# Kernel optimization log

Measured on AMD Instinct MI355X. Metric: run time of the kernel, lower is better.

## Reference

```python
"""Hybrid parallel-mixer backbone for a diffusion / flow-matching generator over latent tokens.

Inputs:
  x     (BATCH, SEQ, D_MODEL)      noisy latent tokens on a (SEQ // GRID_W) x GRID_W grid
  c     (BATCH, D_MODEL)           per-sample conditioning vector (timestep + pooled condition)
  ctx   (BATCH, CTX_LEN, D_MODEL)  context tokens, run as an un-noised prefix through the same layers
  c_ctx (D_MODEL,)                 learned constant modulation vector for context tokens
  plus per-layer parameters stacked on a leading DEPTH axis.
Output:
  (BATCH, SEQ, D_MODEL) latent stream after DEPTH layers.

Each layer: half-step SwiGLU -> parallel token mixing (HGRN2 | RWKV-7 | 2-D neighbourhood
attention | windowed GQA with sink) from one combined input projection, each branch projected to
D_MODEL, merged by per-channel sigmoid gates, one output projection -> half-step SwiGLU.
Every sub-layer is adaLN modulated (shift, scale, gate). Context tokens read only context tokens;
latent tokens read all context tokens and latent tokens.
"""
import jax
import jax.numpy as jnp
from jax import lax

D_MODEL = 2048
BATCH = 1
SEQ = 8192
DEPTH = 2

GRID_W = 64
CTX_LEN = 256
EPS = 1e-6
D_FF = 5632
N_MOD = 9
N_BRANCH = 4
BR_W = 512

HG_HEADS = 4
HG_DK = 128
HG_DV = 128
HG_CHUNK = 64

RW_HEADS = 8
RW_HD = 64
RW_W = RW_HEADS * RW_HD
RW_DECAY_LORA = 64
RW_AAA_LORA = 64
RW_GN_EPS = 64e-5

NA_HEADS = 8
NA_HD = 64
NA_WIN_R = 8
NA_WIN_C = 16

WA_HEADS = 8
WA_KV_HEADS = 2
WA_HD = 64
WA_WINDOW = 128
WA_BLOCK = 128
ROPE_BASE = 10000.0

HG_SPLIT = (HG_HEADS * HG_DK,) * 3 + (HG_HEADS * HG_DV,) * 2
RW_SPLIT = (RW_W,) * 4 + (RW_DECAY_LORA,) * 2 + (RW_AAA_LORA,) * 2
NA_SPLIT = (NA_HEADS * NA_HD,) * 3
WA_SPLIT = (WA_HEADS * WA_HD, WA_KV_HEADS * WA_HD, WA_KV_HEADS * WA_HD)
RW_COLS = sum(RW_SPLIT)
MIX_SPLIT = (sum(HG_SPLIT), RW_COLS, sum(NA_SPLIT), sum(WA_SPLIT), N_BRANCH * D_MODEL)
P_TOTAL = sum(MIX_SPLIT)


def split_cols(t, widths):
    out, start = [], 0
    for w in widths:
        out.append(t[..., start:start + w])
        start += w
    return out


def rmsnorm(x, g):
    x32 = x.astype(jnp.float32)
    y = x32 * lax.rsqrt(jnp.mean(x32 * x32, axis=-1, keepdims=True) + EPS)
    return (y * g.astype(jnp.float32)).astype(x.dtype)


def modulate(x, g, shift, scale):
    return rmsnorm(x, g) * (1.0 + scale[:, None]) + shift[:, None]


def swiglu_half(x, g, shift, scale, gate, wi, wo):
    a, b = split_cols(modulate(x, g, shift, scale) @ wi, (D_FF, D_FF))
    return x + 0.5 * gate[:, None] * ((jax.nn.silu(a) * b) @ wo)


def rope_half(t, pos):
    n = t.shape[-1] // 2
    inv = ROPE_BASE ** (-jnp.arange(n, dtype=jnp.float32) / n)
    ang = pos.astype(jnp.float32)[:, None] * inv[None, :]
    cos, sin = jnp.cos(ang)[None, :, None, :], jnp.sin(ang)[None, :, None, :]
    t32 = t.astype(jnp.float32)
    t1, t2 = t32[..., :n], t32[..., n:]
    return jnp.concatenate([t1 * cos - t2 * sin, t1 * sin + t2 * cos], -1).astype(t.dtype)


def axial_rope(t, rows, cols):
    h = t.shape[-1] // 2
    return jnp.concatenate([rope_half(t[..., :h], rows), rope_half(t[..., h:], cols)], -1)


def context_attention(qc, kc, vc, sink):
    L = kc.shape[1]
    s = jnp.einsum('blkgd,bmkd->bkglm', qc, kc).astype(jnp.float32)
    if sink is not None:
        s_sink = jnp.broadcast_to(sink.astype(jnp.float32)[None, :, :, None, None], s.shape[:-1] + (1,))
        s = jnp.concatenate([s, s_sink], -1)
    p = jax.nn.softmax(s, axis=-1)[..., :L].astype(vc.dtype)
    return jnp.einsum('bkglm,bmkd->blkgd', p, vc)


def gla_chunk_scan(S0, q, logf, k, v, reverse):
    if reverse:
        q, logf, k, v = [jnp.flip(t, axis=1) for t in (q, logf, k, v)]
    B, T, H, K = q.shape
    V = v.shape[-1]
    n = T // HG_CHUNK

    def to_chunks(t):
        return t.reshape(B, n, HG_CHUNK, H, t.shape[-1]).transpose(1, 0, 3, 2, 4)

    lower = jnp.tril(jnp.ones((HG_CHUNK, HG_CHUNK), dtype=bool))[:, :, None]

    def step(S, inp):
        qc, gc, kc, vc = inp
        b = jnp.cumsum(gc, axis=2)
        diff = b[:, :, :, None, :] - b[:, :, None, :, :]
        dec = jnp.exp(jnp.where(lower, diff, -jnp.inf))
        att = jnp.einsum('bhtk,bhsk,bhtsk->bhts', qc, kc, dec)
        o = jnp.einsum('bhts,bhsv->bhtv', att, vc) + jnp.einsum('bhtk,bhkv->bhtv', qc * jnp.exp(b), S)
        b_end = b[:, :, -1]
        S = jnp.exp(b_end)[..., None] * S + jnp.einsum('bhsk,bhsv->bhkv', kc * jnp.exp(b_end[:, :, None] - b), vc)
        return S, o

    S, o = lax.scan(step, S0, tuple(to_chunks(t) for t in (q, logf, k, v)))
    o = o.transpose(1, 0, 3, 2, 4).reshape(B, T, H, V)
    if reverse:
        o = jnp.flip(o, axis=1)
    return S, o


def hgrn2_branch(u, uc, lb_logits, layer, norm_w, need_ctx):
    lbs = []
    for d in range(2):
        cum = jnp.cumsum(jax.nn.softmax(lb_logits[d].astype(jnp.float32), axis=0), axis=0)
        lbs.append(cum[layer] - cum[0])

    def prep(t):
        B, T = t.shape[:2]
        q, f_fw, f_bw, i, g = split_cols(t.astype(jnp.float32), HG_SPLIT)
        heads = lambda a: a.reshape(B, T, HG_HEADS, -1)
        gates = []
        for fr, lb in ((f_fw, lbs[0]), (f_bw, lbs[1])):
            f = lb + (1.0 - lb) * jax.nn.sigmoid(fr)
            gates.append((heads(jnp.log(f)), heads(1.0 - f)))
        return heads(q), heads(i), g, gates

    def finish(o, g, dtype):
        B, T = g.shape[:2]
        o = rmsnorm(o, norm_w.reshape(HG_HEADS, HG_DV)).reshape(B, T, -1)
        return (o * jax.nn.silu(g)).astype(dtype)

    q_l, i_l, g_l, gates_l = prep(u)
    q_c, i_c, g_c, gates_c = prep(uc)
    S0 = jnp.zeros((u.shape[0], HG_HEADS, HG_DK, HG_DV), jnp.float32)
    outs_l, outs_c = [], []
    for d, reverse in enumerate((False, True)):
        S_c, o_c = gla_chunk_scan(S0, q_c, gates_c[d][0], gates_c[d][1], i_c, reverse)
        _, o_l = gla_chunk_scan(S_c, q_l, gates_l[d][0], gates_l[d][1], i_l, reverse)
        outs_l.append(o_l)
        outs_c.append(o_c)
    y = finish(outs_l[0] + outs_l[1], g_l, u.dtype)
    yc = finish(outs_c[0] + outs_c[1], g_c, uc.dtype) if need_ctx else None
    return y, yc


def token_shift(u, taps):
    up = jnp.pad(u, ((0, 0), (1, 1), (0, 0)))
    return taps[0] * up[:, :-2] + taps[1] * up[:, 1:-1] + taps[2] * up[:, 2:]


def rwkv7_prep(t, taps, w0, w2, a0, a2, k_k, k_a):
    B, T = t.shape[:2]
    t = token_shift(t, taps).astype(jnp.float32)
    r, k, v, g, wd_f, wd_b, ad_f, ad_b = split_cols(t, RW_SPLIT)
    heads = lambda a: a.reshape(B, T, RW_HEADS, RW_HD)
    kk = heads(k * k_k)
    kk = kk * lax.rsqrt(jnp.sum(kk * kk, axis=-1, keepdims=True) + EPS)
    dirs = []
    for d, (wd, ad) in enumerate(((wd_f, ad_f), (wd_b, ad_b))):
        log_w = -jax.nn.softplus(-(w0[d] + jnp.tanh(wd) @ w2[d])) - 0.5
        a = jax.nn.sigmoid(a0[d] + ad @ a2[d])
        k_d = k * (1.0 + (a - 1.0) * k_a)
        dirs.append((heads(jnp.exp(-jnp.exp(log_w))), heads(a) * kk, heads(k_d)))
    return heads(r), kk, heads(v), jax.nn.sigmoid(g), dirs


def rwkv7_scan(S0, r, decay, kk, akk, v, kd, reverse):
    def step(S, inp):
        r_t, w_t, kk_t, akk_t, v_t, k_t = inp
        sk = jnp.einsum('bhvk,bhk->bhv', S, kk_t)
        S = S * w_t[:, :, None, :] - sk[..., None] * akk_t[:, :, None, :] + v_t[..., None] * k_t[:, :, None, :]
        return S, jnp.einsum('bhvk,bhk->bhv', S, r_t)

    xs = tuple(jnp.swapaxes(t, 0, 1) for t in (r, decay, kk, akk, v, kd))
    S, o = lax.scan(step, S0, xs, reverse=reverse)
    return S, jnp.swapaxes(o, 0, 1)


def rwkv7_finish(o, prep, r_k, ln_w, ln_b, dtype):
    r, kk, v, g, dirs = prep
    B, T = g.shape[:2]
    mu = jnp.mean(o, axis=-1, keepdims=True)
    var = jnp.mean(jnp.square(o - mu), axis=-1, keepdims=True)
    o = (o - mu) * lax.rsqrt(var + RW_GN_EPS) * ln_w.reshape(RW_HEADS, RW_HD) + ln_b.reshape(RW_HEADS, RW_HD)
    kd_sum = dirs[0][2] + dirs[1][2]
    bonus = jnp.sum(r * kd_sum * r_k, axis=-1, keepdims=True) * v
    return ((o + bonus).reshape(B, T, -1) * g).astype(dtype)


def rwkv7_branch(u, uc, taps, w0, w2, a0, a2, k_k, k_a, r_k, ln_w, ln_b, need_ctx):
    p_l = rwkv7_prep(u, taps, w0, w2, a0, a2, k_k, k_a)
    p_c = rwkv7_prep(uc, taps, w0, w2, a0, a2, k_k, k_a)
    S0 = jnp.zeros((u.shape[0], RW_HEADS, RW_HD, RW_HD), jnp.float32)
    outs_l, outs_c = [], []
    for d, reverse in enumerate((False, True)):
        dec_c, akk_c, kd_c = p_c[4][d]
        dec_l, akk_l, kd_l = p_l[4][d]
        S_c, o_c = rwkv7_scan(S0, p_c[0], dec_c, p_c[1], akk_c, p_c[2], kd_c, reverse)
        _, o_l = rwkv7_scan(S_c, p_l[0], dec_l, p_l[1], akk_l, p_l[2], kd_l, reverse)
        outs_l.append(o_l)
        outs_c.append(o_c)
    y = rwkv7_finish(outs_l[0] + outs_l[1], p_l, r_k, ln_w, ln_b, u.dtype)
    yc = rwkv7_finish(outs_c[0] + outs_c[1], p_c, r_k, ln_w, ln_b, uc.dtype) if need_ctx else None
    return y, yc


def neighborhood_attention(q, k, v, kc, vc, rpb):
    B, T, H, d = q.shape
    rows = T // GRID_W
    wr = min(NA_WIN_R, rows)
    wc = NA_WIN_C
    qg = q.reshape(B, rows, GRID_W, H, d)
    kg = k.reshape(B, rows, GRID_W, H, d)
    vg = v.reshape(B, rows, GRID_W, H, d)
    col = jnp.arange(GRID_W)
    col_idx = jnp.clip(col - wc // 2, 0, GRID_W - wc)[:, None] + jnp.arange(wc)[None, :]
    col_bias_idx = col_idx - col[:, None] + (NA_WIN_C - 1)

    def one_row(i):
        rs = jnp.clip(i - wr // 2, 0, rows - wr)
        row_bias_idx = rs + jnp.arange(wr) - i + (NA_WIN_R - 1)
        kr = lax.dynamic_slice_in_dim(kg, rs, wr, axis=1)[:, :, col_idx]
        vr = lax.dynamic_slice_in_dim(vg, rs, wr, axis=1)[:, :, col_idx]
        qi = lax.dynamic_index_in_dim(qg, i, axis=1, keepdims=False)
        bias = rpb[:, row_bias_idx[:, None, None], col_bias_idx[None]]
        s_loc = jnp.einsum('bjhd,bajchd->bhjac', qi, kr) + bias.transpose(0, 2, 1, 3)[None]
        s_ctx = jnp.einsum('bjhd,blhd->bhjl', qi, kc)
        s = jnp.concatenate([s_loc.reshape(B, H, GRID_W, wr * wc), s_ctx], -1).astype(jnp.float32)
        p = jax.nn.softmax(s, axis=-1).astype(v.dtype)
        p_loc = p[..., :wr * wc].reshape(B, H, GRID_W, wr, wc)
        return jnp.einsum('bhjac,bajchd->bjhd', p_loc, vr) + jnp.einsum('bhjl,blhd->bjhd', p[..., wr * wc:], vc)

    out = lax.map(one_row, jnp.arange(rows))
    return out.transpose(1, 0, 2, 3, 4).reshape(B, T, H, d)


def na_branch(u, uc, qn, kn, rpb, need_ctx):
    def qkv(t):
        B, T = t.shape[:2]
        q, k, v = [a.reshape(B, T, NA_HEADS, NA_HD) for a in split_cols(t, NA_SPLIT)]
        return rmsnorm(q, qn) * NA_HD ** -0.5, rmsnorm(k, kn), v

    q, k, v = qkv(u)
    qc, kc, vc = qkv(uc)
    B, T = u.shape[:2]
    y = neighborhood_attention(q, k, v, kc, vc, rpb).reshape(B, T, -1)
    yc = context_attention(qc[:, :, :, None], kc, vc, None).reshape(B, uc.shape[1], -1) if need_ctx else None
    return y, yc


def window_attention(q, k, v, kc, vc, sink):
    B, T, Hkv, G, d = q.shape
    nb = T // WA_BLOCK
    qb = q.reshape(B, nb, WA_BLOCK, Hkv, G, d)

    def band(t):
        tp = jnp.pad(t, ((0, 0), (WA_BLOCK, WA_BLOCK), (0, 0), (0, 0))).reshape(B, nb + 2, WA_BLOCK, Hkv, d)
        return jnp.concatenate([tp[:, :-2], tp[:, 1:-1], tp[:, 2:]], axis=2)

    kb, vb = band(k), band(v)
    blk = jnp.arange(nb)[:, None, None] * WA_BLOCK
    qpos = blk + jnp.arange(WA_BLOCK)[None, :, None]
    kpos = blk - WA_BLOCK + jnp.arange(3 * WA_BLOCK)[None, None, :]
    valid = (jnp.abs(qpos - kpos) <= WA_WINDOW) & (kpos >= 0) & (kpos < T)
    s_loc = jnp.einsum('bnqkgd,bnskd->bnkgqs', qb, kb).astype(jnp.float32)
    s_loc = jnp.where(valid[None, :, None, None], s_loc, -jnp.inf)
    s_ctx = jnp.einsum('bnqkgd,blkd->bnkgql', qb, kc).astype(jnp.float32)
    s_sink = jnp.broadcast_to(sink.astype(jnp.float32)[None, None, :, :, None, None], s_loc.shape[:-1] + (1,))
    p = jax.nn.softmax(jnp.concatenate([s_loc, s_ctx, s_sink], -1), axis=-1).astype(v.dtype)
    n_loc = 3 * WA_BLOCK
    L = kc.shape[1]
    o = (jnp.einsum('bnkgqs,bnskd->bnqkgd', p[..., :n_loc], vb)
         + jnp.einsum('bnkgql,blkd->bnqkgd', p[..., n_loc:n_loc + L], vc))
    return o.reshape(B, T, Hkv, G, d)


def wa_branch(u, uc, qn, kn, sink, need_ctx):
    G = WA_HEADS // WA_KV_HEADS

    def qkv(t):
        B, T = t.shape[:2]
        q, k, v = split_cols(t, WA_SPLIT)
        q = rmsnorm(q.reshape(B, T, WA_HEADS, WA_HD), qn) * WA_HD ** -0.5
        k = rmsnorm(k.reshape(B, T, WA_KV_HEADS, WA_HD), kn)
        return q, k, v.reshape(B, T, WA_KV_HEADS, WA_HD)

    q, k, v = qkv(u)
    qc, kc, vc = qkv(uc)
    B, T = u.shape[:2]
    pos = jnp.arange(T)
    rows, cols = pos // GRID_W, pos % GRID_W
    q = axial_rope(q, rows, cols)
    k = axial_rope(k, rows, cols)
    sink_g = sink.reshape(WA_KV_HEADS, G)
    y = window_attention(q.reshape(B, T, WA_KV_HEADS, G, WA_HD), k, v, kc, vc, sink_g).reshape(B, T, -1)
    yc = None
    if need_ctx:
        L = uc.shape[1]
        yc = context_attention(qc.reshape(B, L, WA_KV_HEADS, G, WA_HD), kc, vc, sink_g).reshape(B, L, -1)
    return y, yc


def merge_branches(ys, gate_logits, w_branch, w_out):
    B, T = gate_logits.shape[:2]
    yb = jnp.stack(ys, axis=2)
    proj = jnp.einsum('btnw,nwd->btnd', yb, w_branch)
    gates = jax.nn.sigmoid(gate_logits.reshape(B, T, N_BRANCH, D_MODEL))
    return jnp.sum(gates * proj, axis=2) @ w_out


def token_mixing(p, pc, layer, hg_lb, hg_norm, rw_shift, rw_w0, rw_w2, rw_a0, rw_a2, rw_kk, rw_ka, rw_rk,
                 rw_ln_w, rw_ln_b, na_qn, na_kn, na_rpb, wa_qn, wa_kn, wa_sink, w_branch, w_out, need_ctx):
    hg, rw, na, wa, gl = split_cols(p, MIX_SPLIT)
    hg_c, rw_c, na_c, wa_c, gl_c = split_cols(pc, MIX_SPLIT)
    y_a, yc_a = hgrn2_branch(hg, hg_c, hg_lb, layer, hg_norm, need_ctx)
    y_b, yc_b = rwkv7_branch(rw, rw_c, rw_shift, rw_w0, rw_w2, rw_a0, rw_a2, rw_kk, rw_ka, rw_rk,
                             rw_ln_w, rw_ln_b, need_ctx)
    y_c, yc_c = na_branch(na, na_c, na_qn, na_kn, na_rpb, need_ctx)
    y_d, yc_d = wa_branch(wa, wa_c, wa_qn, wa_kn, wa_sink, need_ctx)
    y = merge_branches((y_a, y_b, y_c, y_d), gl, w_branch, w_out)
    yc = merge_branches((yc_a, yc_b, yc_c, yc_d), gl_c, w_branch, w_out) if need_ctx else None
    return y, yc


def setup_inputs(seed: int = 0) -> dict:
    key = jax.random.key(seed)
    ks = iter(jax.random.split(key, 40))
    nrm = lambda shape, s=1.0: s * jax.random.normal(next(ks), shape, jnp.float32)
    L, D = DEPTH, D_MODEL
    shift_base = jnp.array([0.25, 0.5, 0.25], dtype=jnp.float32)[None, :, None]
    return {
        'x': nrm((BATCH, SEQ, D)),
        'c': nrm((BATCH, D)),
        'ctx': nrm((BATCH, CTX_LEN, D)),
        'c_ctx': nrm((D,)),
        'ada_w': nrm((L, D, N_MOD * D), D ** -0.5),
        'ada_b': nrm((L, N_MOD * D), 0.02),
        'norm_ffn1': 1.0 + nrm((L, D), 0.1),
        'norm_mix': 1.0 + nrm((L, D), 0.1),
        'norm_ffn2': 1.0 + nrm((L, D), 0.1),
        'ffn1_wi': nrm((L, D, 2 * D_FF), D ** -0.5),
        'ffn1_wo': nrm((L, D_FF, D), D_FF ** -0.5),
        'ffn2_wi': nrm((L, D, 2 * D_FF), D ** -0.5),
        'ffn2_wo': nrm((L, D_FF, D), D_FF ** -0.5),
        'w_in': nrm((L, D, P_TOTAL), D ** -0.5),
        'hg_lb': nrm((2, L, HG_HEADS * HG_DK)),
        'hg_norm': 1.0 + nrm((L, HG_HEADS * HG_DV), 0.1),
        'rw_shift': shift_base + nrm((L, 3, RW_COLS), 0.05),
        'rw_w0': nrm((L, 2, RW_W), 0.5),
        'rw_w2': nrm((L, 2, RW_DECAY_LORA, RW_W), RW_DECAY_LORA ** -0.5),
        'rw_a0': nrm((L, 2, RW_W), 0.5),
        'rw_a2': nrm((L, 2, RW_AAA_LORA, RW_W), RW_AAA_LORA ** -0.5),
        'rw_kk': 0.85 + nrm((L, RW_W), 0.05),
        'rw_ka': 1.0 + nrm((L, RW_W), 0.05),
        'rw_rk': nrm((L, RW_HEADS, RW_HD), 0.1),
        'rw_ln_w': 1.0 + nrm((L, RW_W), 0.1),
        'rw_ln_b': nrm((L, RW_W), 0.02),
        'na_qn': 1.0 + nrm((L, NA_HD), 0.1),
        'na_kn': 1.0 + nrm((L, NA_HD), 0.1),
        'na_rpb': nrm((L, NA_HEADS, 2 * NA_WIN_R - 1, 2 * NA_WIN_C - 1), 0.1),
        'wa_qn': 1.0 + nrm((L, WA_HD), 0.1),
        'wa_kn': 1.0 + nrm((L, WA_HD), 0.1),
        'wa_sink': nrm((L, WA_HEADS)),
        'w_branch': nrm((L, N_BRANCH, BR_W, D), BR_W ** -0.5),
        'w_out': nrm((L, D, D), D ** -0.5),
    }


def reference(x, c, ctx, c_ctx, ada_w, ada_b, norm_ffn1, norm_mix, norm_ffn2, ffn1_wi, ffn1_wo, ffn2_wi,
              ffn2_wo, w_in, hg_lb, hg_norm, rw_shift, rw_w0, rw_w2, rw_a0, rw_a2, rw_kk, rw_ka, rw_rk,
              rw_ln_w, rw_ln_b, na_qn, na_kn, na_rpb, wa_qn, wa_kn, wa_sink, w_branch, w_out):
    xc = ctx
    mod_splits = (D_MODEL,) * N_MOD
    for l in range(DEPTH):
        need_ctx = l < DEPTH - 1
        m = split_cols(jax.nn.silu(c) @ ada_w[l] + ada_b[l], mod_splits)
        mc = split_cols((jax.nn.silu(c_ctx) @ ada_w[l] + ada_b[l])[None], mod_splits)
        x = swiglu_half(x, norm_ffn1[l], m[0], m[1], m[2], ffn1_wi[l], ffn1_wo[l])
        xc = swiglu_half(xc, norm_ffn1[l], mc[0], mc[1], mc[2], ffn1_wi[l], ffn1_wo[l])
        p = modulate(x, norm_mix[l], m[3], m[4]) @ w_in[l]
        pc = modulate(xc, norm_mix[l], mc[3], mc[4]) @ w_in[l]
        y, yc = token_mixing(p, pc, l, hg_lb, hg_norm[l], rw_shift[l], rw_w0[l], rw_w2[l], rw_a0[l], rw_a2[l],
                             rw_kk[l], rw_ka[l], rw_rk[l], rw_ln_w[l], rw_ln_b[l], na_qn[l], na_kn[l], na_rpb[l],
                             wa_qn[l], wa_kn[l], wa_sink[l], w_branch[l], w_out[l], need_ctx)
        x = x + m[5][:, None] * y
        x = swiglu_half(x, norm_ffn2[l], m[6], m[7], m[8], ffn2_wi[l], ffn2_wo[l])
        if need_ctx:
            xc = xc + mc[5][:, None] * yc
            xc = swiglu_half(xc, norm_ffn2[l], mc[6], mc[7], mc[8], ffn2_wi[l], ffn2_wo[l])
    return x
```

## Files before the change

### kernel.hip

```cpp
#include <hip/hip_runtime.h>
#include <cstdio>
#include <cstdint>

#ifndef PROBE_MODE
#define PROBE_MODE 0
#endif
#ifndef MK_ONE_LAUNCH
#define MK_ONE_LAUNCH 1
#endif

#define LAS __attribute__((address_space(3)))
#define GAS __attribute__((address_space(1)))
typedef unsigned short bf16_t;
typedef short bf16x8 __attribute__((ext_vector_type(8)));
typedef float f32x4 __attribute__((ext_vector_type(4)));
typedef float f32x2 __attribute__((ext_vector_type(2)));
typedef unsigned u32x4 __attribute__((ext_vector_type(4)));
typedef unsigned u32x2 __attribute__((ext_vector_type(2)));

constexpr int D = 2048, SEQ = 8192, CTX = 256, MT = SEQ + CTX, DEPTH = 2, DFF = 5632, NMOD = 9, MODW = NMOD * D;
constexpr int GRID_W = 64;
constexpr int PTOT = 15360, P32W = 4864, PAW = 2304, GLW = 8192;
constexpr int HG_OFF = 0, RW_OFF = 2560, RWC = 2304;
constexpr int NCH = MT / 64;
constexpr int NWAVES = 8, NT = 512;
constexpr float EPS = 1e-6f, RW_GN_EPS = 64e-5f;

constexpr size_t MiB = 1u << 20;
constexpr size_t OFF_CTL = 0, CTL_BYTES = 1 * MiB;
constexpr size_t OFF_W2T = 512 * 1024;
constexpr size_t OFF_MOD = 1 * MiB;
constexpr size_t OFF_MODP = 2 * MiB;
constexpr size_t OFF_WI1 = 11 * MiB, OFF_WO1 = 55 * MiB, OFF_WIN = 77 * MiB, OFF_WBR = 137 * MiB, OFF_WOUT = 145 * MiB, OFF_WI2 = 153 * MiB, OFF_WO2 = 197 * MiB;
constexpr size_t OFF_X = 219 * MiB;
constexpr size_t OFF_H = 285 * MiB;
constexpr size_t OFF_G = 318 * MiB;
constexpr size_t OFF_P32 = 409 * MiB;
constexpr size_t OFF_PA = 566 * MiB;
constexpr size_t OFF_GL = 604 * MiB;
constexpr size_t OFF_HGL = 736 * MiB;
constexpr size_t OFF_HGD = 802 * MiB;
constexpr size_t OFF_SCN = 803 * MiB;
constexpr size_t OFF_VV = 968 * MiB;
constexpr size_t OFF_GS = 985 * MiB;
constexpr size_t OFF_RO = 1002 * MiB;
constexpr size_t OFF_YB = 1035 * MiB;
constexpr size_t OFF_VTN = 1068 * MiB;
constexpr size_t OFF_VTW = 1077 * MiB;
constexpr size_t OFF_PB = 1080 * MiB;
constexpr size_t OFF_MREF = OFF_PB + 65536;
constexpr size_t OFF_SPT = 1081 * MiB;
constexpr size_t OFF_BON = 1114 * MiB;
constexpr size_t OFF_RO2 = 1115 * MiB;
constexpr size_t OFF_KTN = OFF_MODP;
constexpr size_t OFF_KTW = 1148 * MiB;
constexpr size_t WS_END = 1151 * MiB;
constexpr int RW_NCK = MT / 16;
constexpr size_t OFF_RWMG = OFF_G, RWMG_REC = 8192 + 2048;
constexpr size_t OFF_RWH = OFF_SCN, RWH_REC = 16384;
static_assert(16 * (size_t)RW_NCK * RWMG_REC <= 91 * MiB && 16 * (size_t)RW_NCK * RWH_REC <= 165 * MiB, "rwkv chunk records fit their regions");
constexpr int KSPLIT = 32;

constexpr int LDS_BYTES = 147456;
constexpr int RING_BYTES = 131072;
constexpr int MISC_OFF = RING_BYTES + 320;

__device__ __forceinline__ float bf2f(unsigned b) { return __uint_as_float(b << 16); }
__device__ __forceinline__ unsigned f2bf(float f) { unsigned u = __float_as_uint(f); return (u + 0x7fffu + ((u >> 16) & 1u)) >> 16; }
__device__ __forceinline__ unsigned pk2(float lo, float hi) { return f2bf(lo) | (f2bf(hi) << 16); }
__device__ __forceinline__ float wave_sum(float v) {
#pragma unroll
    for (int o = 1; o < 64; o <<= 1) v += __shfl_xor(v, o);
    return v;
}
__device__ __forceinline__ float wave_max(float v) {
#pragma unroll
    for (int o = 1; o < 64; o <<= 1) v = fmaxf(v, __shfl_xor(v, o));
    return v;
}
__device__ __forceinline__ float sigmoidf_(float x) { return 1.0f / (1.0f + expf(-x)); }
__device__ __forceinline__ float siluf_(float x) { return x / (1.0f + expf(-x)); }
typedef float f32x16 __attribute__((ext_vector_type(16)));
#define MFMA32(a, b, c) __builtin_amdgcn_mfma_f32_32x32x16_bf16((a), (b), (c), 0, 0, 0)
#define KOFF(reg) (((reg) & 3) + 8 * ((reg) >> 2))
#define MFMA16(a, b, c) __builtin_amdgcn_mfma_f32_16x16x32_bf16((a), (b), (c), 0, 0, 0)
#define LDS_WAIT() asm volatile("s_waitcnt lgkmcnt(0)" ::: "memory")

__device__ __forceinline__ int seq_row(int d, int j) { return d == 0 ? (j < CTX ? SEQ + j : j - CTX) : (MT - 1 - j); }
__device__ __forceinline__ int row_seq(int d, int r) { return d == 0 ? (r >= SEQ ? r - SEQ : r + CTX) : (MT - 1 - r); }

#define XB_TMO      128
#define XB_XCNT(j)  (256  + 64 * (j))
#define XB_XSUB(j)  (1280 + 64 * (j))
#define XB_XGEN(j)  (2304 + 64 * (j))
#define XB_TOP      3328
#define XB_TOPGEN   3392
#define XCD_BAR_WORDS 3456
#define XB_SPIN_CAP (1u << 18)
__device__ __forceinline__ unsigned xb_ld(unsigned* p)              { return __hip_atomic_load(p, __ATOMIC_RELAXED, __HIP_MEMORY_SCOPE_AGENT); }
__device__ __forceinline__ unsigned xb_add(unsigned* p, unsigned v) { return __hip_atomic_fetch_add(p, v, __ATOMIC_RELAXED, __HIP_MEMORY_SCOPE_AGENT); }
__device__ __forceinline__ unsigned xb_xcc_id() { return (unsigned)__builtin_amdgcn_s_getreg((3 << 11) | 20) & 0xFu; }
#define XB_SPIN(cond, bar) do { unsigned _sp = 0; while (cond) { __builtin_amdgcn_s_sleep(1); \
    if ((++_sp & 255u) == 0u) { if (xb_ld(&(bar)[XB_TMO])) break; if (_sp > XB_SPIN_CAP) { atomicAdd(&(bar)[XB_TMO], 1u); break; } } } } while (0)
struct XcdBarrier { unsigned* bar; unsigned x; volatile LAS unsigned* st; };
__device__ __forceinline__ XcdBarrier xcd_barrier_post(unsigned* bar, volatile LAS unsigned* st) {
    XcdBarrier b; b.bar = bar; b.x = xb_xcc_id(); b.st = st;
    if (threadIdx.x == 0) (void)xb_add(&bar[XB_XCNT(b.x)], 1u);
    return b;
}
__device__ __forceinline__ void xcd_barrier_complete(unsigned* bar, unsigned x, unsigned& nloc, unsigned& nx) {
    const unsigned G = gridDim.x * gridDim.y * gridDim.z;
    unsigned sum, cnt, mine, sp = 0u;
    for (;;) {
        sum = 0u; cnt = 0u; mine = 0u;
#pragma unroll
        for (unsigned j = 0; j < 16; ++j) { const unsigned c = xb_ld(&bar[XB_XCNT(j)]); sum += c; cnt += (c > 0u) ? 1u : 0u; mine = (j == x) ? c : mine; }
        if (sum == G) break;
        __builtin_amdgcn_s_sleep(1);
        if ((++sp & 255u) == 0u) { if (xb_ld(&bar[XB_TMO])) break; if (sp > XB_SPIN_CAP) { atomicAdd(&bar[XB_TMO], 1u); break; } }
    }
    nloc = mine > 0u ? mine : 1u; nx = cnt > 0u ? cnt : 1u;
}
__device__ __forceinline__ void xcd_barrier(const XcdBarrier& b) {
    asm volatile("s_waitcnt vmcnt(0)" ::: "memory");
    __syncthreads();
    if (threadIdx.x == 0) {
        unsigned* bar = b.bar;
        __builtin_amdgcn_s_waitcnt(0);
        unsigned nloc = b.st[0], nx = b.st[1];
        if (nloc == 0u) { xcd_barrier_complete(bar, b.x, nloc, nx); b.st[0] = nloc; b.st[1] = nx; }
        const unsigned old = xb_add(&bar[XB_XSUB(b.x)], 1u);
        const unsigned gen = old / nloc;
        if (old + 1u == (gen + 1u) * nloc) {
            __builtin_amdgcn_fence(__ATOMIC_RELEASE, "agent");
            asm volatile("s_waitcnt vmcnt(0)" ::: "memory");
            const unsigned og = xb_add(&bar[XB_TOP], 1u);
            const unsigned tg = og / nx;
            if (og + 1u == (tg + 1u) * nx) xb_add(&bar[XB_TOPGEN], 1u);
            else XB_SPIN(xb_ld(&bar[XB_TOPGEN]) == tg, bar);
            __builtin_amdgcn_fence(__ATOMIC_ACQUIRE, "agent");
            xb_add(&bar[XB_XGEN(b.x)], 1u);
            asm volatile("s_waitcnt vmcnt(0)" ::: "memory");
        } else {
            XB_SPIN(xb_ld(&bar[XB_XGEN(b.x)]) == gen, bar);
            __builtin_amdgcn_fence(__ATOMIC_ACQUIRE, "agent");
            asm volatile("s_waitcnt vmcnt(0)" ::: "memory");
        }
    }
    __syncthreads();
}

namespace pg8 {
constexpr int BM = 256, BK = 64, HALF = 128, HTB = HALF * BK * 2, STAGE_BYTES = 8 * HTB, NXCD = 8, WGM = 8;
__host__ __device__ __forceinline__ int lds_byte(int r, int c) { const int st = (r >> 4) * 2 + (c >> 5), rr = r & 15, cc = c & 31, ob = rr * 64 + cc * 2; return st * 1024 + (ob ^ (((ob >> 9) & 1) << 5)); }
__host__ __device__ __forceinline__ void stage_rc(int b, int& R, int& C) { const int st = b / 1024, sb = b % 1024, swz = sb ^ (((sb >> 9) & 1) << 5); R = (st >> 1) * 16 + swz / 64; C = (st & 1) * 32 + (swz % 64) / 2; }
__host__ __device__ __forceinline__ int perm32(int rho) { const int n = rho >> 4, i = rho & 15; return 8 * (i >> 2) + 4 * n + (i & 3); }
struct Unit { int pm, pn, ks; };
struct Gemm { const bf16_t* A; const bf16_t* Bt; size_t a_gstride; size_t a_kgs; int a_div, b_mod, b_gcol, pad; };
__device__ __forceinline__ Gemm mkgemm(const bf16_t* A, const bf16_t* Bt) { Gemm g; g.A = A; g.Bt = Bt; g.a_gstride = 0; g.a_kgs = 0; g.a_div = 1 << 20; g.b_mod = 1 << 20; g.b_gcol = 0; g.pad = 0; return g; }
struct StaticOrder {
    int nM, nN, nwg, G, c;
    __host__ __device__ void init(int M, int N, int G_, int c_) { nM = M / BM; nN = N / BM; nwg = nM * nN; G = G_; c = c_; }
    __host__ __device__ bool next(int i, Unit& u) const {
        const long L = (long)i * G + c; if (L >= nwg) return false;
        int wgid = (int)L; { const int q = nwg / NXCD, r = nwg % NXCD, xcd = wgid % NXCD, off = wgid / NXCD; wgid = (xcd < r ? xcd * (q + 1) : r * (q + 1) + (xcd - r) * q) + off; }
        const int nig = WGM * nN, gid = wgid / nig, fm = gid * WGM, gsz = (nM - fm) < WGM ? (nM - fm) : WGM;
        u.pm = fm + ((wgid % nig) % gsz); u.pn = (wgid % nig) / gsz; u.ks = 0; return true;
    }
};
struct SplitOrder {
    int pm, nN, KS, G, c;
    __host__ __device__ bool next(int i, Unit& u) const { const int L = i * G + c; if (L >= nN * KS) return false; u.pm = pm; u.pn = L / KS; u.ks = L % KS; return true; }
};
__device__ __forceinline__ unsigned cvt_pk_bf16(float lo, float hi) { unsigned r; asm volatile("v_cvt_pk_bf16_f32 %0, %1, %2" : "=v"(r) : "v"(lo), "v"(hi)); return r; }

template <class Epi, bool ALIGN_EPI, bool SP2, class Sched, int KE, int LDA, int LDB, int KSS, int AGRP = 0>
__device__ __forceinline__ void gemm_phase(LAS unsigned char* lds, const Gemm g, const Sched& S, const Epi& E, const int tid) {
    const int wid = __builtin_amdgcn_readfirstlane(tid >> 6), lane = tid & 63, wr = wid >> 2, wc = wid & 3, fr = lane & 15, fq = lane >> 4;
    constexpr int nt = KE / BK;
    static_assert(!Epi::MIDK || SP2, "the mid-K hook sits in the SP2 loop only");
    unsigned voffA[2], voffB[2];
#pragma unroll
    for (int i = 0; i < 2; ++i) { int R, C; stage_rc(tid * 16 + i * 8192, R, C); const int Rb = Epi::PERM ? ((R & ~31) + perm32(R & 31)) : R;
        voffA[i] = (unsigned)(R * LDA + C) * 2u; voffB[i] = (unsigned)(Rb * LDB + C) * 2u; }
    const size_t kstep = (size_t)(BK * 2);
    constexpr size_t hstepA = (size_t)HALF * LDA * 2, hstepB = (size_t)HALF * LDB * 2;
    const unsigned ldsw = (unsigned)wid * 1024u;
    const int aoff = lds_byte(wr * 64 + fr, fq * 8), boff = lds_byte(wc * 32 + fr, fq * 8);
#define PG8_SA(b, h) (((b) * 2 + (h)) * HTB)
#define PG8_SB(b, h) ((4 + (b) * 2 + (h)) * HTB)
#define PG8_STAGE(bufoff, gbase, voff) do { _Pragma("unroll") for (int _i = 0; _i < 2; ++_i) \
        __builtin_amdgcn_global_load_lds((const unsigned*)((const char*)(gbase) + (voff)[_i]), (LAS unsigned*)(lds + (bufoff) + ldsw + _i * 8192), 16, 0, 0); } while (0)
#define PG8_LDA(dst, b, h) do { _Pragma("unroll") for (int m = 0; m < 4; ++m) _Pragma("unroll") for (int k = 0; k < 2; ++k) dst[m][k] = *(const LAS bf16x8*)(lds + PG8_SA(b, h) + aoff + m * 2048 + k * 1024); } while (0)
#define PG8_LDB(dst, b, h) do { _Pragma("unroll") for (int n = 0; n < 2; ++n) _Pragma("unroll") for (int k = 0; k < 2; ++k) dst[n][k] = *(const LAS bf16x8*)(lds + PG8_SB(b, h) + boff + n * 2048 + k * 1024); } while (0)
#define PG8_MMA(ai, bj, At, Bt) do { __builtin_amdgcn_s_setprio(1); _Pragma("unroll") for (int m = 0; m < 4; ++m) _Pragma("unroll") for (int n = 0; n < 2; ++n) _Pragma("unroll") for (int k = 0; k < 2; ++k) \
        acc[ai][bj][m][n] = __builtin_amdgcn_mfma_f32_16x16x32_bf16(Bt[n][k], At[m][k], acc[ai][bj][m][n], 0, 0, 0); __builtin_amdgcn_s_setprio(0); } while (0)
#define PG8_WAIT_V(n) asm volatile("s_waitcnt vmcnt(" #n ")" ::: "memory")
#define PG8_WAIT_L(n) asm volatile("s_waitcnt lgkmcnt(" #n ")" ::: "memory")
#define PG8_BAR __builtin_amdgcn_s_barrier()
#define PG8_SCHED __builtin_amdgcn_sched_barrier(0)
#define PG8_ABASE(u) ((const char*)g.A + ((size_t)((u).pn / g.a_div) * g.a_gstride) * 2 + (size_t)(u).pm * 2 * hstepA + (size_t)(u).ks * KSS * 2)
#define PG8_BBASE(u) ((const char*)g.Bt + (size_t)((u).pn % g.b_mod) * 2 * hstepB + ((size_t)((u).pn / g.b_mod) * g.b_gcol + (size_t)(u).ks * KSS) * 2)
#define PG8_AT(tt) (AGRP ? (size_t)((tt) / (AGRP ? AGRP : 1)) * g.a_kgs + (size_t)((tt) % (AGRP ? AGRP : 1)) * kstep : (size_t)(tt) * kstep)
    Unit cur, nxt; int ui = 0;
    if (!S.next(0, cur)) return;
    f32x4 acc[2][2][4][2];
#pragma unroll
    for (int a = 0; a < 2; ++a)
#pragma unroll
        for (int b = 0; b < 2; ++b)
#pragma unroll
            for (int m = 0; m < 4; ++m)
#pragma unroll
                for (int n = 0; n < 2; ++n) acc[a][b][m][n] = (f32x4){0.f, 0.f, 0.f, 0.f};
    bf16x8 At[4][2], B0[2][2], B1[2][2];
    const char* cA = PG8_ABASE(cur); const char* cB = PG8_BBASE(cur);
    if constexpr (SP2) {
        PG8_STAGE(PG8_SB(0, 0), cB, voffB); PG8_STAGE(PG8_SB(0, 1), cB + hstepB, voffB); PG8_STAGE(PG8_SA(0, 0), cA, voffA); PG8_STAGE(PG8_SA(0, 1), cA + hstepA, voffA);
        if (wr == 1) PG8_BAR;
        PG8_WAIT_V(2); PG8_BAR;
        PG8_STAGE(PG8_SB(1, 0), cB + kstep, voffB); PG8_STAGE(PG8_SA(1, 0), cA + kstep, voffA); PG8_STAGE(PG8_SB(1, 1), cB + hstepB + kstep, voffB);
        PG8_WAIT_V(6); PG8_BAR;
    } else {
        PG8_STAGE(PG8_SB(0, 0), cB, voffB); PG8_STAGE(PG8_SA(0, 0), cA, voffA); PG8_STAGE(PG8_SB(0, 1), cB + hstepB, voffB); PG8_STAGE(PG8_SA(0, 1), cA + hstepA, voffA);
        if (wr == 1) PG8_BAR;
        PG8_WAIT_V(4); PG8_BAR;
        PG8_STAGE(PG8_SB(1, 0), cB + kstep, voffB); PG8_STAGE(PG8_SA(1, 0), cA + kstep, voffA); PG8_STAGE(PG8_SB(1, 1), cB + hstepB + kstep, voffB);
        PG8_WAIT_V(6); PG8_BAR;
    }
    for (;;) {
        const bool has_next = S.next(ui + 1, nxt);
        const char* nA = has_next ? PG8_ABASE(nxt) : cA; const char* nB = has_next ? PG8_BBASE(nxt) : cB;
#pragma unroll 1
        for (int t = 0; t < nt; t += 2) {
            const bool last = (t == nt - 2);
            const char* a1 = cA + PG8_AT(t + 1);
            const char* a2 = last ? nA : cA + PG8_AT(t + 2); const char* b2 = last ? nB : cB + (size_t)(t + 2) * kstep;
            const char* a3 = last ? nA + kstep : cA + PG8_AT(t + 3); const char* b3 = b2 + kstep;
            if constexpr (SP2) {
            PG8_LDB(B0, 0, 0); PG8_LDB(B1, 0, 1); PG8_SCHED; PG8_LDA(At, 0, 0); PG8_STAGE(PG8_SA(1, 1), a1 + hstepA, voffA);
            PG8_WAIT_V(8); PG8_WAIT_L(0); PG8_BAR;
            if constexpr (Epi::MIDK) { if (t > 0 && (t % (AGRP ? AGRP : 1)) == 0) { int fr3 = fr, fq3 = fq; asm volatile("" : "+v"(fr3), "+v"(fq3)); E.mid(acc, cur, t / (AGRP ? AGRP : 1), wr, wc, fr3, fq3); } }
            PG8_MMA(0, 0, At, B0); PG8_MMA(0, 1, At, B1); PG8_BAR; PG8_SCHED;
            PG8_LDA(At, 0, 1); PG8_STAGE(PG8_SB(0, 0), b2, voffB); PG8_STAGE(PG8_SB(0, 1), b2 + hstepB, voffB); PG8_STAGE(PG8_SA(0, 0), a2, voffA);
            PG8_WAIT_V(8); PG8_WAIT_L(0); PG8_BAR; PG8_MMA(1, 0, At, B0); PG8_MMA(1, 1, At, B1); PG8_BAR; PG8_SCHED;
            PG8_LDB(B0, 1, 0); PG8_LDB(B1, 1, 1); PG8_SCHED; PG8_LDA(At, 1, 0); PG8_STAGE(PG8_SA(0, 1), a2 + hstepA, voffA);
            PG8_WAIT_V(8); PG8_WAIT_L(0); PG8_BAR; PG8_MMA(0, 0, At, B0); PG8_MMA(0, 1, At, B1); PG8_BAR; PG8_SCHED;
            PG8_LDA(At, 1, 1); PG8_STAGE(PG8_SB(1, 0), b3, voffB); PG8_STAGE(PG8_SB(1, 1), b3 + hstepB, voffB); PG8_STAGE(PG8_SA(1, 0), a3, voffA);
            PG8_WAIT_V(8); PG8_WAIT_L(0); PG8_BAR; PG8_MMA(1, 0, At, B0); PG8_MMA(1, 1, At, B1); PG8_BAR; PG8_SCHED;
            } else {
            PG8_LDB(B0, 0, 0); PG8_SCHED; PG8_LDA(At, 0, 0); PG8_STAGE(PG8_SA(1, 1), a1 + hstepA, voffA);
            PG8_WAIT_L(8); PG8_BAR; PG8_WAIT_L(0); PG8_MMA(0, 0, At, B0); PG8_BAR; PG8_SCHED;
            PG8_LDB(B1, 0, 1); PG8_STAGE(PG8_SB(0, 0), b2, voffB);
            PG8_BAR; PG8_WAIT_L(0); PG8_MMA(0, 1, At, B1); PG8_BAR;
            PG8_LDA(At, 0, 1); PG8_STAGE(PG8_SA(0, 0), a2, voffA);
            PG8_BAR; PG8_WAIT_L(0); PG8_MMA(1, 0, At, B0); PG8_BAR; PG8_SCHED;
            PG8_STAGE(PG8_SB(0, 1), b2 + hstepB, voffB);
            PG8_WAIT_V(6); PG8_BAR; PG8_MMA(1, 1, At, B1); PG8_BAR;
            PG8_LDB(B0, 1, 0); PG8_SCHED; PG8_LDA(At, 1, 0); PG8_STAGE(PG8_SA(0, 1), a2 + hstepA, voffA);
            PG8_WAIT_L(8); PG8_BAR; PG8_WAIT_L(0); PG8_MMA(0, 0, At, B0); PG8_BAR; PG8_SCHED;
            PG8_LDB(B1, 1, 1); PG8_STAGE(PG8_SB(1, 0), b3, voffB);
            PG8_BAR; PG8_WAIT_L(0); PG8_MMA(0, 1, At, B1); PG8_BAR;
            PG8_LDA(At, 1, 1); PG8_STAGE(PG8_SA(1, 0), a3, voffA);
            PG8_BAR; PG8_WAIT_L(0); PG8_MMA(1, 0, At, B0); PG8_BAR; PG8_SCHED;
            PG8_STAGE(PG8_SB(1, 1), b3 + hstepB, voffB);
            PG8_WAIT_V(6); PG8_BAR; PG8_MMA(1, 1, At, B1); PG8_BAR;
            }
        }
        if constexpr (ALIGN_EPI) { if (wr == 0) PG8_BAR; }
        { int fr2 = fr, fq2 = fq; asm volatile("" : "+v"(fr2), "+v"(fq2));
          E(acc, cur, wr, wc, fr2, fq2); }
        if (!has_next) break;
#pragma unroll
        for (int a = 0; a < 2; ++a)
#pragma unroll
            for (int b = 0; b < 2; ++b)
#pragma unroll
                for (int m = 0; m < 4; ++m)
#pragma unroll
                    for (int n = 0; n < 2; ++n) acc[a][b][m][n] = (f32x4){0.f, 0.f, 0.f, 0.f};
        cur = nxt; cA = nA; cB = nB; ++ui;
        if constexpr (ALIGN_EPI) { if (wr == 1) PG8_BAR; }
    }
    PG8_WAIT_V(0);
    if constexpr (!ALIGN_EPI) { if (wr == 0) PG8_BAR; }
    PG8_BAR;
#undef PG8_SA
#undef PG8_SB
#undef PG8_STAGE
#undef PG8_LDA
#undef PG8_LDB
#undef PG8_MMA
#undef PG8_WAIT_V
#undef PG8_WAIT_L
#undef PG8_BAR
#undef PG8_SCHED
#undef PG8_ABASE
#undef PG8_BBASE
#undef PG8_AT
}

struct EpiSwiGLU {
    static constexpr bool PERM = true, MIDK = false;
    bf16_t* O;
    __device__ __forceinline__ void operator()(const f32x4 (&acc)[2][2][4][2], const Unit& u, int wr, int wc, int fr, int fq) const {
        const int row0 = u.pm * BM + wr * 64 + fr, col0 = u.pn * HALF + wc * 32 + 8 * fq;
#pragma unroll
        for (int ai = 0; ai < 2; ++ai)
#pragma unroll
            for (int m = 0; m < 4; ++m) {
                bf16_t* rowp = O + (size_t)(row0 + ai * HALF + m * 16) * DFF + col0;
                float o[8];
#pragma unroll
                for (int n = 0; n < 2; ++n)
#pragma unroll
                    for (int j = 0; j < 4; ++j) { const float a = acc[ai][0][m][n][j], b = acc[ai][1][m][n][j]; o[n * 4 + j] = a / (1.0f + __expf(-a)) * b; }
                u32x4 w; w.x = cvt_pk_bf16(o[0], o[1]); w.y = cvt_pk_bf16(o[2], o[3]); w.z = cvt_pk_bf16(o[4], o[5]); w.w = cvt_pk_bf16(o[6], o[7]);
                *(u32x4*)rowp = w;
            }
    }
};
template <bool HALFGATE> struct EpiResid {
    static constexpr bool PERM = false, MIDK = false;
    float* X; const float* gate_lat; const float* gate_ctx; float* out; const float* base;
    __device__ __forceinline__ void operator()(const f32x4 (&acc)[2][2][4][2], const Unit& u, int wr, int wc, int fr, int fq) const {
        const int row0 = u.pm * BM + wr * 64 + fr, col0 = u.pn * BM + wc * 32 + 4 * fq;
        const float* gp = (u.pm * BM >= SEQ) ? gate_ctx : gate_lat;
#pragma unroll
        for (int bj = 0; bj < 2; ++bj)
#pragma unroll
            for (int n = 0; n < 2; ++n) {
                const f32x4 gv = *(const f32x4*)(gp + col0 + bj * HALF + n * 16) * (HALFGATE ? 0.5f : 1.0f);
#pragma unroll
                for (int ai = 0; ai < 2; ++ai)
#pragma unroll
                    for (int m = 0; m < 4; ++m) {
                        const int row = row0 + ai * HALF + m * 16;
                        float* p = X + (size_t)row * D + col0 + bj * HALF + n * 16;
                        const f32x4 v = *(const f32x4*)(base + (size_t)row * D + col0 + bj * HALF + n * 16) + gv * acc[ai][bj][m][n];
                        *(f32x4*)p = v;
                        if (out != nullptr && row < SEQ) *(f32x4*)(out + (size_t)row * D + col0 + bj * HALF + n * 16) = v;
                    }
            }
    }
};
template <bool HALFGATE> struct EpiPart {
    static constexpr bool PERM = false, MIDK = false;
    float* PART; const float* gate_ctx;
    __device__ __forceinline__ void operator()(const f32x4 (&acc)[2][2][4][2], const Unit& u, int wr, int wc, int fr, int fq) const {
        const int row0 = wr * 64 + fr, col0 = u.pn * BM + wc * 32 + 4 * fq;
        f32x4 gv[2][2];
#pragma unroll
        for (int bj = 0; bj < 2; ++bj)
#pragma unroll
            for (int n = 0; n < 2; ++n) gv[bj][n] = *(const f32x4*)(gate_ctx + col0 + bj * HALF + n * 16) * (HALFGATE ? 0.5f : 1.0f);
#pragma unroll
        for (int ai = 0; ai < 2; ++ai)
#pragma unroll
            for (int m = 0; m < 4; ++m) {
                float* rowp = PART + ((size_t)u.ks * BM + row0 + ai * HALF + m * 16) * D + col0;
#pragma unroll
                for (int bj = 0; bj < 2; ++bj)
#pragma unroll
                    for (int n = 0; n < 2; ++n) *(f32x4*)(rowp + bj * HALF + n * 16) = gv[bj][n] * acc[ai][bj][m][n];
            }
    }
};
struct EpiWin {
    static constexpr bool PERM = true, MIDK = false;
    float* P32; bf16_t* PA; bf16_t* GL; long pn_off;
    __device__ __forceinline__ void operator()(const f32x4 (&acc)[2][2][4][2], const Unit& u0, int wr, int wc, int fr, int fq) const {
        Unit u; u.pm = u0.pm; u.pn = u0.pn + (int)pn_off;
        const int row0 = u.pm * BM + wr * 64 + fr, cin = wc * 32 + 8 * fq;
        if (u.pn < 19) {
#pragma unroll
            for (int ai = 0; ai < 2; ++ai)
#pragma unroll
                for (int m = 0; m < 4; ++m) { float* rowp = P32 + (size_t)(row0 + ai * HALF + m * 16) * P32W + u.pn * BM + cin;
#pragma unroll
                    for (int bj = 0; bj < 2; ++bj) { *(f32x4*)(rowp + bj * HALF) = acc[ai][bj][m][0]; *(f32x4*)(rowp + bj * HALF + 4) = acc[ai][bj][m][1]; } }
        } else {
            bf16_t* base; int ld, colt;
            if (u.pn < 28) { base = PA; ld = PAW; colt = (u.pn - 19) * BM; } else { base = GL; ld = GLW; colt = (u.pn - 28) * BM; }
#pragma unroll
            for (int ai = 0; ai < 2; ++ai)
#pragma unroll
                for (int m = 0; m < 4; ++m) { bf16_t* rowp = base + (size_t)(row0 + ai * HALF + m * 16) * ld + colt + cin;
#pragma unroll
                    for (int bj = 0; bj < 2; ++bj) { const f32x4 v0 = acc[ai][bj][m][0], v1 = acc[ai][bj][m][1];
                        u32x4 w; w.x = cvt_pk_bf16(v0[0], v0[1]); w.y = cvt_pk_bf16(v0[2], v0[3]); w.z = cvt_pk_bf16(v1[0], v1[1]); w.w = cvt_pk_bf16(v1[2], v1[3]);
                        *(u32x4*)(rowp + bj * HALF) = w; } }
        }
    }
};
struct EpiMerge {
    static constexpr bool PERM = true, MIDK = false;
    const bf16_t* GL; bf16_t* PROJ;
    __device__ __forceinline__ void operator()(const f32x4 (&acc)[2][2][4][2], const Unit& u, int wr, int wc, int fr, int fq) const {
        const int row0 = u.pm * BM + wr * 64 + fr, col0 = u.pn * BM + wc * 32 + 8 * fq;
#pragma unroll
        for (int ai = 0; ai < 2; ++ai)
#pragma unroll
            for (int m = 0; m < 4; ++m) { const size_t ro = (size_t)(row0 + ai * HALF + m * 16) * GLW + col0;
#pragma unroll
                for (int bj = 0; bj < 2; ++bj) {
                    const u32x4 gw = *(const u32x4*)(GL + ro + bj * HALF);
                    const f32x4 v0 = acc[ai][bj][m][0], v1 = acc[ai][bj][m][1];
                    float o[8];
                    o[0] = v0[0] / (1.0f + __expf(-bf2f(gw.x & 0xffffu))); o[1] = v0[1] / (1.0f + __expf(-bf2f(gw.x >> 16)));
                    o[2] = v0[2] / (1.0f + __expf(-bf2f(gw.y & 0xffffu))); o[3] = v0[3] / (1.0f + __expf(-bf2f(gw.y >> 16)));
                    o[4] = v1[0] / (1.0f + __expf(-bf2f(gw.z & 0xffffu))); o[5] = v1[1] / (1.0f + __expf(-bf2f(gw.z >> 16)));
                    o[6] = v1[2] / (1.0f + __expf(-bf2f(gw.w & 0xffffu))); o[7] = v1[3] / (1.0f + __expf(-bf2f(gw.w >> 16)));
                    u32x4 w; w.x = cvt_pk_bf16(o[0], o[1]); w.y = cvt_pk_bf16(o[2], o[3]); w.z = cvt_pk_bf16(o[4], o[5]); w.w = cvt_pk_bf16(o[6], o[7]);
                    *(u32x4*)(PROJ + ro + bj * HALF) = w; } }
    }
};
struct EpiMergeF {
    static constexpr bool PERM = true, MIDK = true;
    const bf16_t* GL; bf16_t* MG;
    __device__ __forceinline__ void mid(f32x4 (&acc)[2][2][4][2], const Unit& u, int g, int wr, int wc, int fr, int fq) const {
        const int row0 = u.pm * BM + wr * 64 + fr, col0 = u.pn * BM + wc * 32 + 8 * fq;
#pragma unroll
        for (int ai = 0; ai < 2; ++ai)
#pragma unroll
            for (int m = 0; m < 4; ++m) { const bf16_t* gp = GL + (size_t)(row0 + ai * HALF + m * 16) * GLW + (size_t)(g - 1) * D + col0;
#pragma unroll
                for (int bj = 0; bj < 2; ++bj) {
                    const u32x4 ga = *(const u32x4*)(gp + bj * HALF), gb = *(const u32x4*)(gp + D + bj * HALF);
                    const unsigned wa[4] = {ga.x, ga.y, ga.z, ga.w}, wb[4] = {gb.x, gb.y, gb.z, gb.w};
#pragma unroll
                    for (int j = 0; j < 4; ++j) {
                        const float r0 = (1.0f + __expf(-bf2f(wb[j] & 0xffffu))) * __builtin_amdgcn_rcpf(1.0f + __expf(-bf2f(wa[j] & 0xffffu)));
                        const float r1 = (1.0f + __expf(-bf2f(wb[j] >> 16))) * __builtin_amdgcn_rcpf(1.0f + __expf(-bf2f(wa[j] >> 16)));
                        acc[ai][bj][m][j >> 1][(j & 1) * 2] *= r0; acc[ai][bj][m][j >> 1][(j & 1) * 2 + 1] *= r1;
                    }
                }
            }
    }
    __device__ __forceinline__ void operator()(const f32x4 (&acc)[2][2][4][2], const Unit& u, int wr, int wc, int fr, int fq) const {
        const int row0 = u.pm * BM + wr * 64 + fr, col0 = u.pn * BM + wc * 32 + 8 * fq;
#pragma unroll
        for (int ai = 0; ai < 2; ++ai)
#pragma unroll
            for (int m = 0; m < 4; ++m) { const int row = row0 + ai * HALF + m * 16;
#pragma unroll
                for (int bj = 0; bj < 2; ++bj) {
                    const u32x4 gw = *(const u32x4*)(GL + (size_t)row * GLW + 3 * D + col0 + bj * HALF);
                    const unsigned wg[4] = {gw.x, gw.y, gw.z, gw.w};
                    float o[8];
#pragma unroll
                    for (int j = 0; j < 4; ++j) {
                        o[2 * j] = acc[ai][bj][m][j >> 1][(j & 1) * 2] * __builtin_amdgcn_rcpf(1.0f + __expf(-bf2f(wg[j] & 0xffffu)));
                        o[2 * j + 1] = acc[ai][bj][m][j >> 1][(j & 1) * 2 + 1] * __builtin_amdgcn_rcpf(1.0f + __expf(-bf2f(wg[j] >> 16)));
                    }
                    u32x4 w; w.x = cvt_pk_bf16(o[0], o[1]); w.y = cvt_pk_bf16(o[2], o[3]); w.z = cvt_pk_bf16(o[4], o[5]); w.w = cvt_pk_bf16(o[6], o[7]);
                    *(u32x4*)(MG + (size_t)row * D + col0 + bj * HALF) = w; } }
    }
};
}

enum { I_X = 0, I_C, I_CTX, I_CCTX, I_ADAW, I_ADAB, I_NF1, I_NMIX, I_NF2, I_F1WI, I_F1WO, I_F2WI, I_F2WO, I_WIN, I_HGLB, I_HGNORM, I_RWSHIFT, I_RWW0, I_RWW2, I_RWA0, I_RWA2,
       I_RWKK, I_RWKA, I_RWRK, I_RWLNW, I_RWLNB, I_NAQN, I_NAKN, I_NARPB, I_WAQN, I_WAKN, I_WASINK, I_WBR, I_WOUT, N_IN };
struct Args { const float* in[N_IN]; float* out; unsigned char* ws; int ph_lo, ph_hi; };
struct Ctx {
    LAS unsigned char* lds;
    int tid, lane, wave, bid, G;
    const Args __attribute__((address_space(4)))* ka; float* out; unsigned char* ws;
};
#define WSP(T, off) ((T*)(C.ws + (off)))
__device__ __forceinline__ void relaunder(Ctx& C) {
    int t = C.tid, b = C.bid, g = C.G;
    asm volatile("" : "+v"(t), "+v"(b), "+v"(g));
    C.tid = t; C.lane = t & 63; C.wave = __builtin_amdgcn_readfirstlane(t >> 6); C.bid = __builtin_amdgcn_readfirstlane(b); C.G = __builtin_amdgcn_readfirstlane(g);
}

__device__ __forceinline__ void transpose_item(const float* W, int K, int N, bf16_t* WT, int mode, LAS float* scr, int item, int lane, int ldw = 0, int coff = 0) {
    if (ldw == 0) ldw = K;
    const int nblk = N / 32, kb = item / nblk, nb = item % nblk, k0 = 64 * kb, n0 = 32 * nb;
    int drow0 = n0;
    if (mode == 1) { const int half = n0 / DFF, j0 = n0 % DFF; drow0 = 256 * (j0 / 128) + 128 * half + (j0 % 128); }
    { const int kr = lane >> 3, n4 = lane & 7;
      f32x4 v[8];
#pragma unroll
      for (int i = 0; i < 8; ++i) v[i] = *(const f32x4*)(W + (size_t)(k0 + 8 * i + kr) * N + n0 + 4 * n4);
#pragma unroll
      for (int i = 0; i < 8; ++i)
#pragma unroll
          for (int j = 0; j < 4; ++j) scr[(8 * i + kr) * 33 + 4 * n4 + j] = v[i][j]; }
    LDS_WAIT(); asm volatile("" ::: "memory");
    const int c = lane & 7;
#pragma unroll
    for (int j = 0; j < 4; ++j) { const int n = (lane >> 3) + 8 * j; const LAS float* s = scr + (8 * c) * 33 + n;
        u32x4 o; o.x = pk2(s[0 * 33], s[1 * 33]); o.y = pk2(s[2 * 33], s[3 * 33]); o.z = pk2(s[4 * 33], s[5 * 33]); o.w = pk2(s[6 * 33], s[7 * 33]);
        *(u32x4*)(WT + (size_t)(drow0 + n) * ldw + coff + k0 + 8 * c) = o; }
    LDS_WAIT(); asm volatile("" ::: "memory");
}
constexpr int CV_WI = (D / 64) * (2 * DFF / 32), CV_WO = (DFF / 64) * (D / 32), CV_IN = (D / 64) * (PTOT / 32), CV_BR = (512 / 64) * (D / 32), CV_OUT = (D / 64) * (D / 32);
constexpr int CV_O_WI1 = 0, CV_O_WI2 = CV_WI, CV_O_WO1 = 2 * CV_WI, CV_O_WO2 = CV_O_WO1 + CV_WO, CV_O_IN = CV_O_WO2 + CV_WO, CV_O_BR = CV_O_IN + CV_IN, CV_O_OUT = CV_O_BR + 4 * CV_BR, CV_N = CV_O_OUT + CV_OUT;
constexpr int CV_Q_WI1 = 68 * 8 * 16, CV_Q_IN = 84 * 8 * 16, CV_Q_WI2 = 84 * 8 * 16;
static_assert(CV_Q_WI1 <= CV_WI && CV_Q_IN <= CV_IN && CV_Q_WI2 <= CV_WI, "quotas");
__device__ __forceinline__ void phase_convert(Ctx& C, int l, int mask, int b0, int nbk, int it_lo = 0, int it_hi = CV_N) {
    LAS float* scr = (LAS float*)(C.lds + C.wave * 16384);
    const int gw = b0 * NWAVES + C.wave, NGW = nbk * NWAVES;
    constexpr int I_WI = (D / 64) * (2 * DFF / 32), I_WO = (DFF / 64) * (D / 32), I_IN = (D / 64) * (PTOT / 32), I_BR = (512 / 64) * (D / 32), I_OUT = (D / 64) * (D / 32);
    constexpr int NITEMS = 2 * I_WI + 2 * I_WO + I_IN + 4 * I_BR + I_OUT;
    static_assert(NITEMS == CV_N && I_WI == CV_WI && I_WO == CV_WO && I_IN == CV_IN && I_BR == CV_BR, "item enumeration");
    for (int it = it_lo + gw; it < it_hi; it += NGW) {
        int r = it;
        if (r < I_WI) { if (mask & 1) transpose_item(C.ka->in[I_F1WI] + (size_t)l * D * 2 * DFF, D, 2 * DFF, WSP(bf16_t, OFF_WI1), 1, scr, r, C.lane); continue; } r -= I_WI;
        if (r < I_WI) { if (mask & 2) transpose_item(C.ka->in[I_F2WI] + (size_t)l * D * 2 * DFF, D, 2 * DFF, WSP(bf16_t, OFF_WI2), 1, scr, r, C.lane); continue; } r -= I_WI;
        if (r < I_WO) { if (mask & 4) transpose_item(C.ka->in[I_F1WO] + (size_t)l * DFF * D, DFF, D, WSP(bf16_t, OFF_WO1), 0, scr, r, C.lane); continue; } r -= I_WO;
        if (r < I_WO) { if (mask & 8) transpose_item(C.ka->in[I_F2WO] + (size_t)l * DFF * D, DFF, D, WSP(bf16_t, OFF_WO2), 0, scr, r, C.lane); continue; } r -= I_WO;
        if (r < I_IN) { if (mask & 16) transpose_item(C.ka->in[I_WIN] + (size_t)l * D * PTOT, D, PTOT, WSP(bf16_t, OFF_WIN), 0, scr, r, C.lane); continue; } r -= I_IN;
        if (r < 4 * I_BR) { const int g = r / I_BR; if (mask & 32) transpose_item(C.ka->in[I_WBR] + ((size_t)l * 4 + g) * 512 * D, 512, D, WSP(bf16_t, OFF_WBR), 0, scr, r % I_BR, C.lane, 4 * 512, g * 512); continue; } r -= 4 * I_BR;
        if (mask & 64) transpose_item(C.ka->in[I_WOUT] + (size_t)l * D * D, D, D, WSP(bf16_t, OFF_WOUT), 0, scr, r, C.lane);
    }
    if (!(mask & 64)) return;
    bf16_t* W2T = WSP(bf16_t, OFF_W2T);
    for (int idx = b0 * NT + C.tid; idx < 2 * 2 * 512 * 8; idx += nbk * NT) {
        const int k8 = idx & 7, col = (idx >> 3) & 511, m = (idx >> 12) & 1, d = idx >> 13;
        const float* src = (m == 0 ? C.ka->in[I_RWW2] : C.ka->in[I_RWA2]) + ((size_t)(l * 2 + d) * 64 + 8 * k8) * 512 + col;
        u32x4 w; w.x = pk2(src[0], src[512]); w.y = pk2(src[1024], src[1536]); w.z = pk2(src[2048], src[2560]); w.w = pk2(src[3072], src[3584]);
        *(u32x4*)(W2T + ((size_t)((d * 2 + m) * 512 + col) * 64 + 8 * k8)) = w;
    }
}

__device__ __forceinline__ void phase_ada_partial(Ctx& C) {
    float* modp = WSP(float, OFF_MODP);
    for (int u = C.bid; u < DEPTH * 9 * KSPLIT; u += C.G) {
        const int l = u / (9 * KSPLIT), rem = u % (9 * KSPLIT), cg = rem / KSPLIT, ks = rem % KSPLIT;
        const int col = cg * 2048 + C.tid * 4;
        const float* W = C.ka->in[I_ADAW] + (size_t)l * D * MODW;
        f32x4 a0 = {0.f, 0.f, 0.f, 0.f}, a1 = {0.f, 0.f, 0.f, 0.f};
#pragma unroll 16
        for (int i = ks * 64; i < ks * 64 + 64; ++i) {
            const float c0 = C.ka->in[I_C][i], c1 = C.ka->in[I_CCTX][i];
            const float s0 = siluf_(c0), s1 = siluf_(c1);
            const f32x4 w = *(const f32x4*)(W + (size_t)i * MODW + col);
            a0 += w * s0; a1 += w * s1;
        }
        *(f32x4*)(modp + ((size_t)(l * KSPLIT + ks) * 2 + 0) * MODW + col) = a0;
        *(f32x4*)(modp + ((size_t)(l * KSPLIT + ks) * 2 + 1) * MODW + col) = a1;
    }
}
__device__ __forceinline__ void phase_ada_reduce(Ctx& C) {
    const float* modp = WSP(float, OFF_MODP); float* mod = WSP(float, OFF_MOD);
    for (int e = C.bid * NT + C.tid; e < DEPTH * 2 * MODW; e += C.G * NT) {
        const int l = e / (2 * MODW), s = (e / MODW) % 2, j = e % MODW;
        float a = C.ka->in[I_ADAB][(size_t)l * MODW + j];
        for (int ks = 0; ks < KSPLIT; ++ks) a += modp[((size_t)(l * KSPLIT + ks) * 2 + s) * MODW + j];
        mod[e] = a;
    }
}
__device__ __forceinline__ const float* mod_ptr(Ctx& C, int l, int s, int idx) { return WSP(float, OFF_MOD) + ((size_t)(l * 2 + s) * NMOD + idx) * D; }

__device__ __forceinline__ void phase_norm(Ctx& C, int l, const float* gw  , int shift_idx, int nparts, int rows, int src) {
    const int gwv = C.bid * NWAVES + C.wave, NGW = C.G * NWAVES;
    float* X = WSP(float, OFF_X); bf16_t* H = WSP(bf16_t, OFF_H); const float* PART = WSP(float, OFF_P32);
    for (int r = gwv; r < rows; r += NGW) {
        const int s = r >= SEQ ? 1 : 0;
        const float* sh = mod_ptr(C, l, s, shift_idx); const float* sc = mod_ptr(C, l, s, shift_idx + 1);
        f32x4* xr = (f32x4*)(X + (size_t)r * D) + C.lane;
        const f32x4* xin = (src == 0 || (src == 2 && s == 0)) ? (const f32x4*)xr : (s == 0 ? (const f32x4*)(C.ka->in[I_X] + (size_t)r * D) + C.lane : (const f32x4*)(C.ka->in[I_CTX] + (size_t)(r - SEQ) * D) + C.lane);
        f32x4 v[8]; float ss = 0.f;
#pragma unroll
        for (int j = 0; j < 8; ++j) v[j] = xin[64 * j];
        if (s == 1 && nparts > 0) {
            for (int ks = 0; ks < nparts; ++ks) {
                const f32x4* pr = (const f32x4*)(PART + ((size_t)ks * 256 + (r - SEQ)) * D) + C.lane;
#pragma unroll
                for (int j = 0; j < 8; ++j) v[j] += pr[64 * j];
            }
#pragma unroll
            for (int j = 0; j < 8; ++j) xr[64 * j] = v[j];
        }
#pragma unroll
        for (int j = 0; j < 8; ++j) ss += (v[j].x * v[j].x + v[j].y * v[j].y) + (v[j].z * v[j].z + v[j].w * v[j].w);
        const float rstd = rsqrtf(wave_sum(ss) * (1.0f / D) + EPS);
        u32x2* o8 = (u32x2*)(H + (size_t)r * D) + C.lane;
#pragma unroll
        for (int j = 0; j < 8; ++j) {
            const int c = (64 * j + C.lane) * 4;
            const f32x4 g4 = *(const f32x4*)(gw + c), s4 = *(const f32x4*)(sc + c), h4 = *(const f32x4*)(sh + c);
            const f32x4 y = (v[j] * rstd) * g4 * (s4 + 1.0f) + h4;
            u32x2 w; w.x = pk2(y.x, y.y); w.y = pk2(y.z, y.w); o8[64 * j] = w;
        }
    }
}

__device__ __forceinline__ float xrow_sum(float x) {
    auto s = __builtin_amdgcn_permlane16_swap(__float_as_uint(x), __float_as_uint(x), false, false);
    x = __uint_as_float(s[0]) + __uint_as_float(s[1]);
    auto t = __builtin_amdgcn_permlane32_swap(__float_as_uint(x), __float_as_uint(x), false, false);
    return __uint_as_float(t[0]) + __uint_as_float(t[1]);
}
template <int CTRL> __device__ __forceinline__ float dppf(float x) { return __builtin_bit_cast(float, __builtin_amdgcn_mov_dpp(__builtin_bit_cast(int, x), CTRL, 0xf, 0xf, true)); }
__device__ __forceinline__ float row16_sum(float x) { x += dppf<0xB1>(x); x += dppf<0x4E>(x); x += dppf<0x124>(x); x += dppf<0x128>(x); return x; }
__device__ __forceinline__ float wave_sum_fast(float x) { return xrow_sum(row16_sum(x)); }
#define WAVE_LDS_FENCE() asm volatile("s_waitcnt lgkmcnt(0)" ::: "memory")
__device__ __forceinline__ void phase_rw_prep(Ctx& C, int l, int b0, int nb) {
    constexpr int TB = 16;
    const float* P = WSP(float, OFF_P32); float* VV = WSP(float, OFF_VV); float* GS = WSP(float, OFF_GS); float* RO = WSP(float, OFF_RO); float* BON = WSP(float, OFF_BON);
    LAS float* lin = (LAS float*)C.lds;
    LAS unsigned char* wl = C.lds + 16384 + C.wave * 14592;
    LAS unsigned char* RA = wl; LAS float* MAT = (LAS float*)(wl + 10496);
    const float* taps = C.ka->in[I_RWSHIFT] + (size_t)l * 3 * RWC;
    const int c = C.tid, h = c >> 6, e = c & 63, lane = C.lane;
    const float kkw = C.ka->in[I_RWKK][l * 512 + c], kaw = C.ka->in[I_RWKA][l * 512 + c], rkw = C.ka->in[I_RWRK][l * 512 + c];
    for (int unit = b0; unit < 2 * RW_NCK; unit += nb) {
        const int d = unit & 1, sq_ = RW_NCK - 1 - (unit >> 1), grp = d == 0 ? (sq_ + RW_NCK - 16) % RW_NCK : RW_NCK - 1 - sq_;
        const int r0 = grp * TB;
        const bool hp0 = (r0 != 0 && r0 != SEQ), hnl = (r0 + TB != SEQ && r0 + TB != MT);
        __syncthreads();
        { int c_ = C.tid; asm volatile("" : "+v"(c_)); const int c = c_;
        if (c < 128) {
            const int col = 2048 + (c < 64 ? d * 64 + c : 128 + d * 64 + (c - 64));
            const float t0 = taps[col], t1 = taps[RWC + col], t2 = taps[2 * RWC + col];
            const float* pc = P + (size_t)r0 * P32W + RW_OFF + col;
            float prev = hp0 ? pc[-(long)P32W] : 0.f, cur = pc[0];
#pragma unroll
            for (int t = 0; t < TB; ++t) {
                const float nxt = (t + 1 < TB || hnl) ? pc[(size_t)(t + 1) * P32W] : 0.f;
                const float v = t0 * prev + t1 * cur + t2 * nxt;
                *(LAS bf16_t*)((LAS unsigned char*)lin + ((c >> 6) * 16 + t) * 144 + 2 * (c & 63)) = (bf16_t)f2bf(c < 64 ? 1.0f - 2.0f * __builtin_amdgcn_rcpf(1.0f + __expf(2.0f * v)) : v);
                prev = cur; cur = nxt;
            }
        }
        if (d == 0) {
            const int col = 3 * 512 + c;
            const float t0 = taps[col], t1 = taps[RWC + col], t2 = taps[2 * RWC + col];
            const float* pc = P + (size_t)r0 * P32W + RW_OFF + col;
            float prev = hp0 ? pc[-(long)P32W] : 0.f, cur = pc[0];
#pragma unroll
            for (int t = 0; t < TB; ++t) {
                const float nxt = (t + 1 < TB || hnl) ? pc[(size_t)(t + 1) * P32W] : 0.f;
                const float v = t0 * prev + t1 * cur + t2 * nxt;
                GS[(size_t)(r0 + t) * 512 + c] = __builtin_amdgcn_rcpf(1.0f + __expf(-v));
                prev = cur; cur = nxt;
            }
        }
        }
        __syncthreads();
        {
            int ln_ = C.lane; asm volatile("" : "+v"(ln_));
            const int lane = ln_, e = ln_, c = h * 64 + ln_;
            float xr[TB], xk[TB], xv[TB], kkn[TB];
#pragma unroll
            for (int q = 0; q < 3; ++q) {
                const int col = q * 512 + c;
                const float t0 = taps[col], t1 = taps[RWC + col], t2 = taps[2 * RWC + col];
                const float* pc = P + (size_t)r0 * P32W + RW_OFF + col;
                float prev = hp0 ? pc[-(long)P32W] : 0.f, cur = pc[0];
#pragma unroll
                for (int t = 0; t < TB; ++t) {
                    const float nxt = (t + 1 < TB || hnl) ? pc[(size_t)(t + 1) * P32W] : 0.f;
                    const float v = t0 * prev + t1 * cur + t2 * nxt;
                    if (q == 0) xr[t] = v; else if (q == 1) xk[t] = v; else { xv[t] = v; if (d == 0) VV[(size_t)(r0 + t) * 512 + c] = v; }
                    prev = cur; cur = nxt;
                }
            }
#pragma unroll
            for (int t = 0; t < TB; ++t) { const float kk0 = xk[t] * kkw; kkn[t] = kk0 * rsqrtf(wave_sum_fast(kk0 * kk0) + EPS); }
            __builtin_amdgcn_sched_barrier(0);
            float At[TB], Rt[TB], Vs[TB];
            unsigned Btp[TB / 2], Ktp[TB / 2];
            float gam;
            {
                float z[TB], az[TB];
                {
                    const bf16_t* W2T = WSP(bf16_t, OFF_W2T);
                    LAS float* ZB = (LAS float*)RA;
                    const int tl = lane & 15, q4 = lane >> 4;
#pragma unroll
                    for (int m = 0; m < 2; ++m) {
                        bf16x8 af[2];
#pragma unroll
                        for (int s2 = 0; s2 < 2; ++s2) af[s2] = *(const LAS bf16x8*)((LAS unsigned char*)lin + (m * 16 + tl) * 144 + s2 * 64 + q4 * 16);
#pragma unroll
                        for (int nt4 = 0; nt4 < 4; ++nt4) {
                            const bf16_t* bp = W2T + ((size_t)((d * 2 + m) * 512 + h * 64 + 16 * nt4 + tl) * 64 + 8 * q4);
                            f32x4 a4 = {0.f, 0.f, 0.f, 0.f};
#pragma unroll
                            for (int s2 = 0; s2 < 2; ++s2) a4 = MFMA16(af[s2], *(const bf16x8*)(bp + 32 * s2), a4);
#pragma unroll
                            for (int reg = 0; reg < 4; ++reg) ZB[(m * 16 + 4 * q4 + reg) * 64 + 16 * nt4 + tl] = a4[reg];
                        }
                    }
                    WAVE_LDS_FENCE();
                    const float zb = C.ka->in[I_RWW0][(l * 2 + d) * 512 + c], ab = C.ka->in[I_RWA0][(l * 2 + d) * 512 + c];
#pragma unroll
                    for (int t = 0; t < TB; ++t) { z[t] = zb + ZB[t * 64 + e]; az[t] = ab + ZB[(16 + t) * 64 + e]; }
                    WAVE_LDS_FENCE();
                }
                float g = 1.0f, btp = 0.f, ktp = 0.f;
#pragma unroll
                for (int i = 0; i < TB; ++i) {
                    const int t = d ? TB - 1 - i : i;
                    const float y = -z[t]; const float sp = fmaxf(y, 0.f) + __logf(1.0f + __expf(-fabsf(y)));
                    const float decay = __expf(-__expf(-sp - 0.5f));
                    const float a = __builtin_amdgcn_rcpf(1.0f + __expf(-az[t]));
                    const float kd = xk[t] * (1.0f + (a - 1.0f) * kaw);
                    { const float bsum = wave_sum_fast(xr[t] * kd * rkw);
                      if (lane == 0) BON[((size_t)d * MT + r0 + t) * 8 + h] = bsum; }
                    const float gm1 = g; g *= decay; const float ig = __builtin_amdgcn_rcpf(g);
                    const float at = -kkn[t] * gm1, bt = a * kkn[t] * ig, kt = kd * ig, rt = xr[t] * g;
                    At[i] = at; Rt[i] = rt; Vs[i] = xv[t];
                    *(LAS bf16_t*)(RA + 0 * 2304 + i * 144 + 2 * e) = (bf16_t)pg8::cvt_pk_bf16(at, at); *(LAS bf16_t*)(RA + 1 * 2304 + i * 144 + 2 * e) = (bf16_t)pg8::cvt_pk_bf16(bt, bt);
                    *(LAS bf16_t*)(RA + 2 * 2304 + i * 144 + 2 * e) = (bf16_t)pg8::cvt_pk_bf16(kt, kt); *(LAS bf16_t*)(RA + 3 * 2304 + i * 144 + 2 * e) = (bf16_t)pg8::cvt_pk_bf16(rt, rt);
                    if (i & 1) { Btp[i >> 1] = pg8::cvt_pk_bf16(btp, bt); Ktp[i >> 1] = pg8::cvt_pk_bf16(ktp, kt); } else { btp = bt; ktp = kt; }
                }
                gam = g;
            }
            __builtin_amdgcn_sched_barrier(0);
            WAVE_LDS_FENCE();
            {
                const int jl = lane & 15, q = lane >> 4;
                bf16x8 fa[2], fb[2], fk[2], fr[2];
#pragma unroll
                for (int s2 = 0; s2 < 2; ++s2) {
                    fa[s2] = *(const LAS bf16x8*)(RA + 0 * 2304 + jl * 144 + s2 * 64 + q * 16); fb[s2] = *(const LAS bf16x8*)(RA + 1 * 2304 + jl * 144 + s2 * 64 + q * 16);
                    fk[s2] = *(const LAS bf16x8*)(RA + 2 * 2304 + jl * 144 + s2 * 64 + q * 16); fr[s2] = *(const LAS bf16x8*)(RA + 3 * 2304 + jl * 144 + s2 * 64 + q * 16);
                }
                f32x4 gAL = {0.f, 0.f, 0.f, 0.f}, gBL = gAL, gP = gAL, gQ = gAL;
#pragma unroll
                for (int s2 = 0; s2 < 2; ++s2) { gAL = MFMA16(fa[s2], fb[s2], gAL); gBL = MFMA16(fa[s2], fk[s2], gBL); gP = MFMA16(fr[s2], fb[s2], gP); gQ = MFMA16(fr[s2], fk[s2], gQ); }
#pragma unroll
                for (int reg = 0; reg < 4; ++reg) { const int i = 4 * q + reg;
                    MAT[0 * 256 + i * 16 + jl] = jl < i ? gAL[reg] : 0.f; MAT[1 * 256 + i * 16 + jl] = jl < i ? gBL[reg] : 0.f;
                    MAT[2 * 256 + i * 16 + jl] = jl <= i ? gP[reg] : 0.f; MAT[3 * 256 + i * 16 + jl] = jl <= i ? gQ[reg] : 0.f; }
            }
            WAVE_LDS_FENCE();
            __builtin_amdgcn_sched_barrier(0);
            {
                u32x4 w0, w1;
                w0.x = Btp[0]; w0.y = Btp[1]; w0.z = Btp[2]; w0.w = Btp[3]; w1.x = Btp[4]; w1.y = Btp[5]; w1.z = Btp[6]; w1.w = Btp[7];
                *(LAS u32x4*)(RA + 0 * 2048 + e * 32) = w0; *(LAS u32x4*)(RA + 0 * 2048 + e * 32 + 16) = w1;
                w0.x = Ktp[0]; w0.y = Ktp[1]; w0.z = Ktp[2]; w0.w = Ktp[3]; w1.x = Ktp[4]; w1.y = Ktp[5]; w1.z = Ktp[6]; w1.w = Ktp[7];
                *(LAS u32x4*)(RA + 1 * 2048 + e * 32) = w0; *(LAS u32x4*)(RA + 1 * 2048 + e * 32 + 16) = w1;
#pragma unroll
                for (int i2 = 0; i2 < 4; ++i2) { w0[i2] = pg8::cvt_pk_bf16(Vs[2 * i2], Vs[2 * i2 + 1]); w1[i2] = pg8::cvt_pk_bf16(Vs[8 + 2 * i2], Vs[8 + 2 * i2 + 1]); }
                *(LAS u32x4*)(RA + 2 * 2048 + e * 32) = w0; *(LAS u32x4*)(RA + 2 * 2048 + e * 32 + 16) = w1;
                *(LAS float*)(RA + 10240 + 4 * e) = gam;
            }
            __builtin_amdgcn_sched_barrier(0);
            float Gv[TB];
            {
                float X1[TB];
#pragma unroll
                for (int i = 0; i < TB; ++i) {
                    __builtin_amdgcn_sched_barrier(0);
                    float al[16];
#pragma unroll
                    for (int g4 = 0; g4 < 4; ++g4) { const f32x4 u = *(const LAS f32x4*)(MAT + 0 * 256 + i * 16 + 4 * g4); al[4 * g4] = u.x; al[4 * g4 + 1] = u.y; al[4 * g4 + 2] = u.z; al[4 * g4 + 3] = u.w; }
                    float x1 = At[i];
#pragma unroll
                    for (int m = 0; m < TB; ++m) if (m < i) x1 = __builtin_fmaf(al[m], X1[m], x1);
                    X1[i] = x1;
                }
#pragma unroll
                for (int i = 0; i < TB; ++i) {
                    __builtin_amdgcn_sched_barrier(0);
                    float pm[16];
#pragma unroll
                    for (int g4 = 0; g4 < 4; ++g4) { const f32x4 u = *(const LAS f32x4*)(MAT + 2 * 256 + i * 16 + 4 * g4); pm[4 * g4] = u.x; pm[4 * g4 + 1] = u.y; pm[4 * g4 + 2] = u.z; pm[4 * g4 + 3] = u.w; }
                    float gv = Rt[i];
#pragma unroll
                    for (int m = 0; m < TB; ++m) if (m <= i) gv = __builtin_fmaf(pm[m], X1[m], gv);
                    Gv[i] = gv;
                }
                u32x4 w0, w1;
#pragma unroll
                for (int i2 = 0; i2 < 4; ++i2) { w0[i2] = pg8::cvt_pk_bf16(X1[2 * i2], X1[2 * i2 + 1]); w1[i2] = pg8::cvt_pk_bf16(X1[8 + 2 * i2], X1[8 + 2 * i2 + 1]); }
                *(LAS u32x4*)(RA + 3 * 2048 + e * 32) = w0; *(LAS u32x4*)(RA + 3 * 2048 + e * 32 + 16) = w1;
            }
            __builtin_amdgcn_sched_barrier(0);
            {
                float X2[TB];
#pragma unroll
                for (int i = 0; i < TB; ++i) {
                    __builtin_amdgcn_sched_barrier(0);
                    float al[16], bl[16];
#pragma unroll
                    for (int g4 = 0; g4 < 4; ++g4) { const f32x4 u = *(const LAS f32x4*)(MAT + 0 * 256 + i * 16 + 4 * g4), v = *(const LAS f32x4*)(MAT + 1 * 256 + i * 16 + 4 * g4);
                        al[4 * g4] = u.x; al[4 * g4 + 1] = u.y; al[4 * g4 + 2] = u.z; al[4 * g4 + 3] = u.w; bl[4 * g4] = v.x; bl[4 * g4 + 1] = v.y; bl[4 * g4 + 2] = v.z; bl[4 * g4 + 3] = v.w; }
                    float x2 = 0.f;
#pragma unroll
                    for (int m = 0; m < TB; ++m) if (m < i) { x2 = __builtin_fmaf(bl[m], Vs[m], x2); x2 = __builtin_fmaf(al[m], X2[m], x2); }
                    X2[i] = x2;
                }
#pragma unroll
                for (int i = 0; i < TB; ++i) {
                    __builtin_amdgcn_sched_barrier(0);
                    float pm[16], qm[16];
#pragma unroll
                    for (int g4 = 0; g4 < 4; ++g4) { const f32x4 u = *(const LAS f32x4*)(MAT + 2 * 256 + i * 16 + 4 * g4), v = *(const LAS f32x4*)(MAT + 3 * 256 + i * 16 + 4 * g4);
                        pm[4 * g4] = u.x; pm[4 * g4 + 1] = u.y; pm[4 * g4 + 2] = u.z; pm[4 * g4 + 3] = u.w; qm[4 * g4] = v.x; qm[4 * g4 + 1] = v.y; qm[4 * g4 + 2] = v.z; qm[4 * g4 + 3] = v.w; }
                    float o0 = 0.f;
#pragma unroll
                    for (int m = 0; m < TB; ++m) if (m <= i) { o0 = __builtin_fmaf(pm[m], X2[m], o0); o0 = __builtin_fmaf(qm[m], Vs[m], o0); }
                    RO[((size_t)d * MT + r0 + (d ? TB - 1 - i : i)) * 512 + c] = o0;
                }
                u32x4 w0, w1;
#pragma unroll
                for (int i2 = 0; i2 < 4; ++i2) { w0[i2] = pg8::cvt_pk_bf16(X2[2 * i2], X2[2 * i2 + 1]); w1[i2] = pg8::cvt_pk_bf16(X2[8 + 2 * i2], X2[8 + 2 * i2 + 1]); }
                *(LAS u32x4*)(RA + 4 * 2048 + e * 32) = w0; *(LAS u32x4*)(RA + 4 * 2048 + e * 32 + 16) = w1;
            }
            WAVE_LDS_FENCE();
            __builtin_amdgcn_sched_barrier(0);
            {
                LAS bf16_t* GI = (LAS bf16_t*)MAT;
                const int sg = e >> 5, jp = 4 * ((e >> 4) & 1) + (e & 3), qg = (e & 15) >> 2;
#pragma unroll
                for (int i = 0; i < TB; ++i) GI[(sg * 64 + qg * 16 + i) * 8 + jp] = (bf16_t)f2bf(Gv[i]);
            }
            __builtin_amdgcn_sched_barrier(0);
            const int seqc = d == 0 ? (grp + 16) % RW_NCK : RW_NCK - 1 - grp;
            const size_t rec = (size_t)(d * 8 + h) * RW_NCK + seqc;
            {
                const int r = lane & 31, hh = lane >> 5;
                bf16x8 fBT[2], fKT[2], fVT[2], fW1[2], fU0[2];
#pragma unroll
                for (int blk = 0; blk < 2; ++blk) {
                    fBT[blk] = *(const LAS bf16x8*)(RA + 0 * 2048 + (32 * blk + r) * 32 + hh * 16); fKT[blk] = *(const LAS bf16x8*)(RA + 1 * 2048 + (32 * blk + r) * 32 + hh * 16);
                    fVT[blk] = *(const LAS bf16x8*)(RA + 2 * 2048 + (32 * blk + r) * 32 + hh * 16); fW1[blk] = *(const LAS bf16x8*)(RA + 3 * 2048 + (32 * blk + r) * 32 + hh * 16);
                    fU0[blk] = *(const LAS bf16x8*)(RA + 4 * 2048 + (32 * blk + r) * 32 + hh * 16);
                }
                float gk[2][16];
#pragma unroll
                for (int mb = 0; mb < 2; ++mb)
#pragma unroll
                    for (int reg = 0; reg < 16; ++reg) gk[mb][reg] = *(const LAS float*)(RA + 10240 + 4 * (32 * mb + KOFF(reg) + 4 * hh));
                WAVE_LDS_FENCE();
                float* Hrec = (float*)(C.ws + OFF_RWH + rec * RWH_REC);
                LAS bf16_t* MI = (LAS bf16_t*)RA;
#pragma unroll
                for (int mb = 0; mb < 2; ++mb)
#pragma unroll
                    for (int nbk = 0; nbk < 2; ++nbk) {
                        f32x16 aM, aH;
#pragma unroll
                        for (int i = 0; i < 16; ++i) { aM[i] = 0.f; aH[i] = 0.f; }
                        aM = MFMA32(fBT[mb], fW1[nbk], aM);
                        aH = MFMA32(fBT[mb], fU0[nbk], aH); aH = MFMA32(fKT[mb], fVT[nbk], aH);
                        const int col = 32 * nbk + r;
#pragma unroll
                        for (int g4 = 0; g4 < 4; ++g4) {
                            const int kb = 2 * mb + (g4 >> 1), q2 = 2 * (g4 & 1) + hh;
                            f32x4 hv; hv.x = gk[mb][4 * g4] * aH[4 * g4]; hv.y = gk[mb][4 * g4 + 1] * aH[4 * g4 + 1]; hv.z = gk[mb][4 * g4 + 2] * aH[4 * g4 + 2]; hv.w = gk[mb][4 * g4 + 3] * aH[4 * g4 + 3];
                            *(f32x4*)(Hrec + (((col >> 4) * 4 + kb) * 64 + q2 * 16 + (col & 15)) * 4) = hv;
                        }
                        const int sm = col >> 5, jpm = 4 * ((col >> 4) & 1) + (col & 3), qm2 = (col & 15) >> 2;
#pragma unroll
                        for (int reg = 0; reg < 16; ++reg) {
                            const int kp = 32 * mb + KOFF(reg) + 4 * hh;
                            const float mv = gk[mb][reg] * ((kp == col ? 1.0f : 0.0f) + aM[reg]);
                            MI[(((kp >> 4) * 2 + sm) * 64 + qm2 * 16 + (kp & 15)) * 8 + jpm] = (bf16_t)f2bf(mv);
                        }
                    }
                WAVE_LDS_FENCE();
                unsigned char* MGrec = C.ws + OFF_RWMG + rec * RWMG_REC;
#pragma unroll
                for (int it = 0; it < 8; ++it) *(u32x4*)(MGrec + (size_t)(it * 64 + lane) * 16) = *(const LAS u32x4*)(RA + (it * 64 + lane) * 16);
#pragma unroll
                for (int it = 0; it < 2; ++it) *(u32x4*)(MGrec + 8192 + (size_t)(it * 64 + lane) * 16) = *(const LAS u32x4*)((LAS unsigned char*)MAT + (it * 64 + lane) * 16);
                WAVE_LDS_FENCE();
            }
        }
    }
}

struct PrepW { float nw[4][4]; float inv[4]; };
__device__ __forceinline__ void attn_prep_unit(Ctx& C, const PrepW& W, bf16_t* PA, int u, int lane) {
    const int li = lane & 15, g = lane >> 4;
    const int rp = u / 13, v = u - rp * 13;
    int r, col, kind;
    if (v < 12) { const int k6 = v % 6; r = 2 * rp + v / 6; kind = k6 >> 1; col = (kind == 0 ? 0 : kind == 1 ? 512 : 1536) + 256 * (k6 & 1) + 64 * g; }
    else { r = 2 * rp + (g >> 1); kind = 3; col = 2048 + 64 * (g & 1); }
    bf16_t* p = PA + (size_t)r * PAW + col + 4 * li;
    const uint2 raw = *(const uint2*)p;
    float x[4] = {bf2f(raw.x & 0xffffu), bf2f(raw.x >> 16), bf2f(raw.y & 0xffffu), bf2f(raw.y >> 16)};
    const float ss = row16_sum(x[0] * x[0] + x[1] * x[1] + x[2] * x[2] + x[3] * x[3]);
    const float rs = rsqrtf(ss * (1.0f / 64.0f) + EPS) * ((kind & 1) ? 1.0f : 0.125f);
    float y[4];
#pragma unroll
    for (int j = 0; j < 4; ++j) y[j] = x[j] * rs * (kind == 0 ? W.nw[0][j] : kind == 1 ? W.nw[1][j] : kind == 2 ? W.nw[2][j] : W.nw[3][j]);
    if (kind >= 2 && r < SEQ) {
        const int pos = (li >> 3) ? (r & 63) : (r >> 6);
        const bool lo = (li & 7) < 4;
        const int src = lane + (lo ? 4 : -4);
#pragma unroll
        for (int j = 0; j < 4; ++j) {
            const float ang = (float)pos * W.inv[j];
            const float sn = __sinf(ang), cs = __cosf(ang);
            const float yp = __shfl(y[j], src);
            y[j] = lo ? (y[j] * cs - yp * sn) : (yp * sn + y[j] * cs);
        }
    }
    uint2 o; o.x = pk2(y[0], y[1]); o.y = pk2(y[2], y[3]);
    if (!(kind & 1)) *(uint2*)p = o;
    else {
        const int hd = (col - (kind == 1 ? 512 : 2048)) >> 6;
        bf16_t* kt = (kind == 1 ? WSP(bf16_t, OFF_KTN) : WSP(bf16_t, OFF_KTW)) + (size_t)(hd * (MT / 32) + (r >> 5)) * 2048;
        *(uint2*)(kt + ((((li >> 2) * 64 + ((li >> 1) & 1) * 32 + (r & 31)) << 3) + 4 * (li & 1))) = o;
    }
}
__device__ __forceinline__ void phase_attn_prep(Ctx& C, int l, int w0, int nw) {
    bf16_t* PA = WSP(bf16_t, OFF_PA);
    const int lane = C.lane, li = lane & 15;
    PrepW W;
#pragma unroll
    for (int j = 0; j < 4; ++j) {
        W.nw[0][j] = C.ka->in[I_NAQN][l * 64 + 4 * li + j]; W.nw[1][j] = C.ka->in[I_NAKN][l * 64 + 4 * li + j];
        W.nw[2][j] = C.ka->in[I_WAQN][l * 64 + 4 * li + j]; W.nw[3][j] = C.ka->in[I_WAKN][l * 64 + 4 * li + j];
        W.inv[j] = powf(10000.0f, -(float)(4 * (li & 3) + j) / 16.0f);
    }
    for (int u = w0; u < (MT / 2) * 13; u += nw) attn_prep_unit(C, W, PA, u, lane);
}

__device__ __forceinline__ float hg_lb(Ctx& C, int l, int d, int c) {
    if (l == 0) return 0.f;
    const float a0 = C.ka->in[I_HGLB][(size_t)(d * DEPTH + 0) * 512 + c], a1 = C.ka->in[I_HGLB][(size_t)(d * DEPTH + 1) * 512 + c];
    const float m = fmaxf(a0, a1); const float e0 = expf(a0 - m), e1 = expf(a1 - m);
    return e1 / (e0 + e1);
}
struct HgThread { float lc[16], kd[16]; float tot[4]; };
__device__ __forceinline__ void hg_gates(Ctx& C, int l, int d, int h, int tc, int k, int J, LAS float* TOT, HgThread& T) {
    const float* P = WSP(float, OFF_P32);
    const float lb = hg_lb(C, l, d, h * 128 + k);
    float gg[16];
#pragma unroll
    for (int i = 0; i < 16; ++i) {
        const float fr = P[(size_t)(64 * tc + 16 * J + i) * P32W + 512 + d * 512 + h * 128 + k];
        const float f = lb + (1.0f - lb) * sigmoidf_(fr);
        gg[i] = __logf(f); T.kd[i] = 1.0f - f;
    }
    if (d == 0) { float a = 0.f;
#pragma unroll
        for (int i = 0; i < 16; ++i) { a += gg[i]; T.lc[i] = a; }
        TOT[J * 128 + k] = a;
    } else { float a = 0.f;
#pragma unroll
        for (int i = 15; i >= 0; --i) { a += gg[i]; T.lc[i] = a; }
        TOT[J * 128 + k] = a;
    }
    __syncthreads();
#pragma unroll
    for (int m = 0; m < 4; ++m) T.tot[m] = TOT[m * 128 + k];
}
__device__ __forceinline__ void hg_it(Ctx& C, int h, int tc, int v, int J, LAS unsigned char* IT) {
    const float* P = WSP(float, OFF_P32);
    float x[16];
#pragma unroll
    for (int i = 0; i < 16; ++i) x[i] = P[(size_t)(64 * tc + 16 * J + i) * P32W + 1536 + h * 128 + v];
    u32x4 w0, w1;
    w0.x = pk2(x[0], x[1]); w0.y = pk2(x[2], x[3]); w0.z = pk2(x[4], x[5]); w0.w = pk2(x[6], x[7]);
    w1.x = pk2(x[8], x[9]); w1.y = pk2(x[10], x[11]); w1.z = pk2(x[12], x[13]); w1.w = pk2(x[14], x[15]);
    *(LAS u32x4*)(IT + v * 144 + J * 32) = w0; *(LAS u32x4*)(IT + v * 144 + J * 32 + 16) = w1;
}
__device__ __forceinline__ void phase_hg_A(Ctx& C, int l, int b0, int nb) {
    float* HGL = WSP(float, OFF_HGL); float* HGD = WSP(float, OFF_HGD);
    LAS unsigned char* KT = C.lds;
    LAS unsigned char* IT = C.lds + 18432;
    LAS float* TOT = (LAS float*)(C.lds + 36864);
    const int k = C.tid & 127, J = C.tid >> 7;
    unsigned* ctr = WSP(unsigned, OFF_CTL) + 71680 + l;
    LAS int* su = (LAS int*)(C.lds + 40960);
    int nxt = 0;
    if (C.tid == 0) nxt = (int)atomicAdd(ctr, 1u);
    for (;;) {
        __syncthreads();
        if (C.tid == 0) *su = nxt;
        __syncthreads();
        const int u = *su;
        if (u >= 2 * 4 * NCH) break;
        if (C.tid == 0) nxt = (int)atomicAdd(ctr, 1u);
        const int d = u / (4 * NCH), h = (u / NCH) % 4, c = u % NCH;
        const int tc = d == 0 ? (c + NCH - 4) % NCH : NCH - 1 - c;
        HgThread T; hg_gates(C, l, d, h, tc, k, J, TOT, T);
        float rest = 0.f;
#pragma unroll
        for (int m = 0; m < 4; ++m) if (d == 0 ? (m >= J) : (m <= J)) rest += T.tot[m];
        float kh[16];
#pragma unroll
        for (int i = 0; i < 16; ++i) kh[i] = T.kd[i] * __expf(rest - T.lc[i]);
        { u32x4 w0, w1;
          w0.x = pk2(kh[0], kh[1]); w0.y = pk2(kh[2], kh[3]); w0.z = pk2(kh[4], kh[5]); w0.w = pk2(kh[6], kh[7]);
          w1.x = pk2(kh[8], kh[9]); w1.y = pk2(kh[10], kh[11]); w1.z = pk2(kh[12], kh[13]); w1.w = pk2(kh[14], kh[15]);
          *(LAS u32x4*)(KT + k * 144 + J * 32) = w0; *(LAS u32x4*)(KT + k * 144 + J * 32 + 16) = w1; }
        hg_it(C, h, tc, k, J, IT);
        if (J == 0) HGD[(size_t)((d * 4 + h) * NCH + c) * 128 + k] = __expf((T.tot[0] + T.tot[1]) + (T.tot[2] + T.tot[3]));
        __syncthreads();
        const int r = C.lane & 31, hh = C.lane >> 5, vb = C.wave >> 1;
        float* outp = HGL + (size_t)((d * 4 + h) * NCH + c) * 16384;
#pragma unroll
        for (int t2 = 0; t2 < 2; ++t2) {
            const int kb = 2 * (C.wave & 1) + t2;
            f32x16 acc;
#pragma unroll
            for (int i = 0; i < 16; ++i) acc[i] = 0.f;
#pragma unroll
            for (int st = 0; st < 4; ++st) {
                const bf16x8 af = *(const LAS bf16x8*)(IT + (32 * vb + r) * 144 + st * 32 + hh * 16);
                const bf16x8 bf = *(const LAS bf16x8*)(KT + (32 * kb + r) * 144 + st * 32 + hh * 16);
                acc = MFMA32(af, bf, acc);
            }
#pragma unroll
            for (int reg = 0; reg < 16; ++reg) outp[(size_t)(32 * vb + KOFF(reg) + 4 * hh) * 128 + 32 * kb + r] = acc[reg];
        }
    }
}
__device__ __forceinline__ void phase_hg_B(Ctx& C, int b0, int nb) {
    const float* HGL = WSP(float, OFF_HGL); const float* HGD = WSP(float, OFF_HGD); bf16_t* SPT = WSP(bf16_t, OFF_SPT);
    for (int e = b0 * NT + C.tid; e < 8 * 8192; e += nb * NT) {
        const int dh = e >> 13, vk = (e & 8191) * 2, k = vk & 127;
        float s0 = 0.f, s1 = 0.f;
        const float* p = HGL + (size_t)dh * NCH * 16384 + vk; const float* dp = HGD + (size_t)dh * NCH * 128 + k; bf16_t* o = SPT + (size_t)dh * NCH * 16384 + vk;
        static_assert(NCH % 12 == 0, "twelve chunks per batch");
#pragma unroll 1
        for (int c0 = 0; c0 < NCH; c0 += 12) {
            float2 Lc[12], Dc[12];
#pragma unroll
            for (int i = 0; i < 12; ++i) { Lc[i] = *(const float2*)(p + (size_t)(c0 + i) * 16384); Dc[i] = *(const float2*)(dp + (c0 + i) * 128); }
#pragma unroll
            for (int i = 0; i < 12; ++i) { *(unsigned*)(o + (size_t)(c0 + i) * 16384) = pk2(s0, s1); s0 = Dc[i].x * s0 + Lc[i].x; s1 = Dc[i].y * s1 + Lc[i].y; }
        }
    }
}
__device__ __forceinline__ void phase_hg_C(Ctx& C, int l, int b0, int nb, int nch  ) {
    const float* P = WSP(float, OFF_P32); const bf16_t* SPT = WSP(bf16_t, OFF_SPT); bf16_t* YB = WSP(bf16_t, OFF_YB);
    LAS unsigned char* KS = C.lds;
    LAS unsigned char* QJ = C.lds + 17408;
    LAS unsigned char* IT = C.lds + 17408 + 69632;
    LAS float* TOT = (LAS float*)(C.lds + 105472);
    LAS float* RED = (LAS float*)(C.lds + 107520);
    const int k = C.tid & 127, J = C.tid >> 7;
    const int tl = C.lane & 15, qd = C.lane >> 4, I = C.wave >> 1, vh = C.wave & 1;
    for (int u = b0; u < 4 * nch; u += nb) {
        const int h = u / nch, tc = u % nch;
        f32x4 oT[4];
#pragma unroll
        for (int i = 0; i < 4; ++i) oT[i] = (f32x4){0.f, 0.f, 0.f, 0.f};
#pragma unroll 1
        for (int d = 0; d < 2; ++d) {
            const int cd = d == 0 ? (tc + 4) % NCH : NCH - 1 - tc;
            __syncthreads();
            {
                HgThread T; hg_gates(C, l, d, h, tc, k, J, TOT, T);
                float qv[16];
#pragma unroll
                for (int i = 0; i < 16; ++i) qv[i] = P[(size_t)(64 * tc + 16 * J + i) * P32W + h * 128 + k];
#pragma unroll
                for (int i = 0; i < 16; ++i) *(LAS bf16_t*)(KS + (16 * J + i) * 272 + 2 * k) = (bf16_t)f2bf(T.kd[i] * __expf(fminf(-T.lc[i], 80.f)));
#pragma unroll
                for (int Jp = 0; Jp < 4; ++Jp) {
                    if (d == 0 ? (Jp > J) : (Jp < J)) continue;
                    float Pj = 0.f;
#pragma unroll
                    for (int m = 0; m < 4; ++m) if (d == 0 ? (m >= Jp && m < J) : (m > J && m <= Jp)) Pj += T.tot[m];
#pragma unroll
                    for (int i = 0; i < 16; ++i) *(LAS bf16_t*)(QJ + (Jp * 64 + 16 * J + i) * 272 + 2 * k) = (bf16_t)f2bf(qv[i] * __expf(T.lc[i] + Pj));
                }
                hg_it(C, h, tc, k, J, IT);
            }
            __syncthreads();
            u32x2 att[4];
#pragma unroll
            for (int Jb = 0; Jb < 4; ++Jb) {
                att[Jb] = (u32x2){0u, 0u};
                if (d == 0 ? (Jb > I) : (Jb < I)) continue;
                f32x4 acc = {0.f, 0.f, 0.f, 0.f};
#pragma unroll
                for (int ks = 0; ks < 4; ++ks) {
                    const bf16x8 af = *(const LAS bf16x8*)(KS + (16 * Jb + tl) * 272 + ks * 64 + qd * 16);
                    const bf16x8 bf = *(const LAS bf16x8*)(QJ + (Jb * 64 + 16 * I + tl) * 272 + ks * 64 + qd * 16);
                    acc = MFMA16(af, bf, acc);
                }
                if (Jb == I) {
#pragma unroll
                    for (int reg = 0; reg < 4; ++reg) { const int sl = 4 * qd + reg; const bool valid = d == 0 ? (sl <= tl) : (sl >= tl); acc[reg] = valid ? acc[reg] : 0.f; }
                }
                att[Jb].x = pk2(acc[0], acc[1]); att[Jb].y = pk2(acc[2], acc[3]);
            }
#pragma unroll
            for (int pr = 0; pr < 2; ++pr) {
                const int Ja = 2 * pr, Jc = 2 * pr + 1;
                const bool anyv = d == 0 ? (Ja <= I) : (Jc >= I);
                if (!anyv) continue;
                u32x4 bw; bw.x = att[Ja].x; bw.y = att[Ja].y; bw.z = att[Jc].x; bw.w = att[Jc].y;
                const bf16x8 bf = __builtin_bit_cast(bf16x8, bw);
#pragma unroll
                for (int vb = 0; vb < 4; ++vb) {
                    const int v = 16 * (4 * vh + vb) + tl;
                    const u32x2 a0 = *(const LAS u32x2*)(IT + v * 144 + Ja * 32 + qd * 8), a1 = *(const LAS u32x2*)(IT + v * 144 + Jc * 32 + qd * 8);
                    u32x4 aw; aw.x = a0.x; aw.y = a0.y; aw.z = a1.x; aw.w = a1.y;
                    oT[vb] = MFMA16(__builtin_bit_cast(bf16x8, aw), bf, oT[vb]);
                }
            }
            const bf16_t* sp = SPT + (size_t)((d * 4 + h) * NCH + cd) * 16384;
            const int Je = d == 0 ? 0 : 3;
#pragma unroll
            for (int ks = 0; ks < 4; ++ks) {
                const bf16x8 bf = *(const LAS bf16x8*)(QJ + (Je * 64 + 16 * I + tl) * 272 + ks * 64 + qd * 16);
#pragma unroll
                for (int vb = 0; vb < 4; ++vb) {
                    const bf16x8 af = *(const bf16x8*)(sp + (size_t)(16 * (4 * vh + vb) + tl) * 128 + ks * 32 + qd * 8);
                    oT[vb] = MFMA16(af, bf, oT[vb]);
                }
            }
        }
        float ss = 0.f;
#pragma unroll
        for (int vb = 0; vb < 4; ++vb) ss += (oT[vb][0] * oT[vb][0] + oT[vb][1] * oT[vb][1]) + (oT[vb][2] * oT[vb][2] + oT[vb][3] * oT[vb][3]);
        ss += __shfl_xor(ss, 16); ss += __shfl_xor(ss, 32);
        __syncthreads();
        if (qd == 0) RED[C.wave * 16 + tl] = ss;
        __syncthreads();
        const float rstd = rsqrtf((RED[(2 * I) * 16 + tl] + RED[(2 * I + 1) * 16 + tl]) * (1.0f / 128.0f) + EPS);
        const int row = 64 * tc + 16 * I + tl;
#pragma unroll
        for (int vb = 0; vb < 4; ++vb) {
            const int v0 = 16 * (4 * vh + vb) + 4 * qd;
            const f32x4 nw = *(const f32x4*)(C.ka->in[I_HGNORM] + l * 512 + h * 128 + v0);
            const f32x4 gv = *(const f32x4*)(P + (size_t)row * P32W + 2048 + h * 128 + v0);
            u32x2 w; w.x = pg8::cvt_pk_bf16(oT[vb][0] * rstd * nw.x * siluf_(gv.x), oT[vb][1] * rstd * nw.y * siluf_(gv.y));
            w.y = pg8::cvt_pk_bf16(oT[vb][2] * rstd * nw.z * siluf_(gv.z), oT[vb][3] * rstd * nw.w * siluf_(gv.w));
            *(u32x2*)(YB + (size_t)row * 512 + h * 128 + v0) = w;
        }
    }
}

constexpr int RW_NJOBS = 64, RW_RING = 9, RW_SLOT = 14336;
__device__ __forceinline__ void phase_rw_scan(Ctx& C, int b0, int nb) {
    float* RO2 = WSP(float, OFF_RO2);
    LAS unsigned char* slot = C.lds;
    const int lane = C.lane, wv = C.wave;
    for (int jb = b0; jb < RW_NJOBS; jb += nb) {
        const int x = jb & 7, y = jb >> 3, dh = x * 2 + (y >> 2), vs = y & 3, d = dh >> 3, h = dh & 7;
        const unsigned char* mg = C.ws + OFF_RWMG + (size_t)dh * RW_NCK * RWMG_REC;
        const unsigned char* hr = C.ws + OFF_RWH + (size_t)dh * RW_NCK * RWH_REC + (size_t)vs * 4096;
        __syncthreads();
#define RW_PIECE(cc, i) __builtin_amdgcn_global_load_lds((const unsigned*)(((i) < 10 ? mg + (size_t)(cc) * RWMG_REC + (size_t)((i) * 64 + lane) * 16 : hr + (size_t)(cc) * RWH_REC + (size_t)(((i) - 10) * 64 + lane) * 16)), \
            (LAS unsigned*)(slot + ((cc) % RW_RING) * RW_SLOT + (i) * 1024), 16, 0, 0)
        if (wv >= 1) {
#pragma unroll 1
            for (int k8 = 0; k8 < 8; ++k8) { RW_PIECE(k8, wv - 1); RW_PIECE(k8, wv + 6); } }
        f32x4 acc[4];
#pragma unroll
        for (int i = 0; i < 4; ++i) acc[i] = (f32x4){0.f, 0.f, 0.f, 0.f};
        const int vl = lane & 15, q = lane >> 4;
        struct Ops { bf16x8 g[2], m[4][2]; f32x4 h[4]; };
#define RW_LDS_LOAD(R, ck) do { const LAS unsigned char* sl_ = slot + ((ck) % RW_RING) * RW_SLOT; \
            _Pragma("unroll") for (int s2 = 0; s2 < 2; ++s2) R.g[s2] = *(const LAS bf16x8*)(sl_ + 8192 + (s2 * 64 + lane) * 16); \
            _Pragma("unroll") for (int kb = 0; kb < 4; ++kb) { R.h[kb] = *(const LAS f32x4*)(sl_ + 10240 + (kb * 64 + lane) * 16); \
                _Pragma("unroll") for (int s2 = 0; s2 < 2; ++s2) R.m[kb][s2] = *(const LAS bf16x8*)(sl_ + ((kb * 2 + s2) * 64 + lane) * 16); } } while (0)
#define RW_LOADER_STEP(ck) do { if ((ck) >= 0) { const int nn = (ck) + 8 < RW_NCK ? (ck) + 8 : RW_NCK - 1; \
                __builtin_amdgcn_global_load_lds((const unsigned*)(mg + (size_t)nn * RWMG_REC + (size_t)((wv - 1) * 64 + lane) * 16), (LAS unsigned*)(slot + (((ck) + 8) % RW_RING) * RW_SLOT + (wv - 1) * 1024), 16, 0, 0); \
                __builtin_amdgcn_global_load_lds((const unsigned*)((wv + 6) < 10 ? mg + (size_t)nn * RWMG_REC + (size_t)((wv + 6) * 64 + lane) * 16 : hr + (size_t)nn * RWH_REC + (size_t)((wv + 6 - 10) * 64 + lane) * 16), (LAS unsigned*)(slot + (((ck) + 8) % RW_RING) * RW_SLOT + (wv + 6) * 1024), 16, 0, 0); } \
            asm volatile("s_waitcnt vmcnt(12)" ::: "memory"); } while (0)
#define RW_BAR() do { asm volatile("s_waitcnt lgkmcnt(0)" ::: "memory"); __builtin_amdgcn_s_barrier(); asm volatile("" ::: "memory"); } while (0)
        if (wv >= 1) {
            RW_LOADER_STEP(-2);
            asm volatile("" ::: "memory"); __builtin_amdgcn_s_barrier(); asm volatile("" ::: "memory");
            RW_LOADER_STEP(-1);
            RW_BAR();
#pragma unroll 1
            for (int cc = 0; cc < RW_NCK; ++cc) {
                int lane = C.lane; asm volatile("" : "+v"(lane));
                RW_LOADER_STEP(cc);
                RW_BAR();
            }
        } else {
            asm volatile("" ::: "memory"); __builtin_amdgcn_s_barrier(); asm volatile("" ::: "memory");
            Ops RA, RB;
            RW_LDS_LOAD(RA, 0);
            RW_BAR();
#define RW_SB() __builtin_amdgcn_sched_barrier(0)
#define RW_LG(s2_) *(const LAS bf16x8*)(sln_ + 8192 + ((s2_) * 64 + lane) * 16)
#define RW_LH(kb_) *(const LAS f32x4*)(sln_ + 10240 + ((kb_) * 64 + lane) * 16)
#define RW_LM(kb_, s2_) *(const LAS bf16x8*)(sln_ + (((kb_) * 2 + (s2_)) * 64 + lane) * 16)
#define RW_COMPUTE(R, RN, cc_) do { \
                bf16x8 bfr[2]; \
                asm volatile("s_nop 7\n\ts_nop 7" ::: "memory"); \
                _Pragma("unroll") for (int s2 = 0; s2 < 2; ++s2) { u32x4 w; w.x = pg8::cvt_pk_bf16(acc[2 * s2][0], acc[2 * s2][1]); w.y = pg8::cvt_pk_bf16(acc[2 * s2][2], acc[2 * s2][3]); w.z = pg8::cvt_pk_bf16(acc[2 * s2 + 1][0], acc[2 * s2 + 1][1]); w.w = pg8::cvt_pk_bf16(acc[2 * s2 + 1][2], acc[2 * s2 + 1][3]); \
                    bfr[s2] = __builtin_bit_cast(bf16x8, w); } \
                const int rc = d == 0 ? ((cc_) + RW_NCK - 16) % RW_NCK : RW_NCK - 1 - (cc_); \
                float* rop = rop0 + (size_t)rc * (16 * 512); \
                const LAS unsigned char* sln_ = slot + (((cc_) + 1 < RW_NCK ? (cc_) + 1 : RW_NCK - 1) % RW_RING) * RW_SLOT; \
                f32x4 oacc = {0.f, 0.f, 0.f, 0.f}; \
                RW_SB(); \
                oacc = MFMA16(R.g[0], bfr[0], oacc);           RN.g[0] = RW_LG(0);    RN.g[1] = RW_LG(1);    RW_SB(); \
                oacc = MFMA16(R.g[1], bfr[1], oacc);           RN.m[0][0] = RW_LM(0, 0); RN.m[0][1] = RW_LM(0, 1); RW_SB(); \
                acc[0] = MFMA16(R.m[0][0], bfr[0], R.h[0]);    RN.h[0] = RW_LH(0);    RN.m[1][0] = RW_LM(1, 0); RW_SB(); \
                acc[1] = MFMA16(R.m[1][0], bfr[0], R.h[1]);    RN.m[1][1] = RW_LM(1, 1); RN.h[1] = RW_LH(1);    RW_SB(); \
                acc[2] = MFMA16(R.m[2][0], bfr[0], R.h[2]);    RN.m[2][0] = RW_LM(2, 0); RN.m[2][1] = RW_LM(2, 1); RW_SB(); \
                acc[3] = MFMA16(R.m[3][0], bfr[0], R.h[3]);    RN.h[2] = RW_LH(2);    RN.m[3][0] = RW_LM(3, 0); RW_SB(); \
                acc[0] = MFMA16(R.m[0][1], bfr[1], acc[0]);    RN.m[3][1] = RW_LM(3, 1); RN.h[3] = RW_LH(3);    RW_SB(); \
                acc[1] = MFMA16(R.m[1][1], bfr[1], acc[1]);    rop[0] = oacc[0]; rop[rstep] = oacc[1];           RW_SB(); \
                acc[2] = MFMA16(R.m[2][1], bfr[1], acc[2]);    rop[2 * rstep] = oacc[2]; rop[3 * rstep] = oacc[3]; RW_SB(); \
                acc[3] = MFMA16(R.m[3][1], bfr[1], acc[3]); \
                RW_SB(); \
                RW_BAR(); } while (0)
            static_assert(RW_NCK % 2 == 0, "two chunks per trip");
            float* const rop0 = RO2 + (size_t)d * MT * 512 + (size_t)(d ? 15 - 4 * q : 4 * q) * 512 + h * 64 + 16 * vs + vl;
            const long rstep = d ? -512 : 512;
#pragma unroll 1
            for (int cc = 0; cc < RW_NCK; cc += 2) { RW_COMPUTE(RA, RB, cc); RW_COMPUTE(RB, RA, cc + 1); }
#undef RW_COMPUTE
#undef RW_SB
#undef RW_LG
#undef RW_LH
#undef RW_LM
        }
#undef RW_LDS_LOAD
#undef RW_LOADER_STEP
#undef RW_BAR
        asm volatile("s_waitcnt vmcnt(0)" ::: "memory");
#undef RW_PIECE
    }
}
__device__ __forceinline__ void phase_rw_finish(Ctx& C, int l, int w0, int nw, int rows) {
    const float* VV = WSP(float, OFF_VV); const float* GS = WSP(float, OFF_GS); const float* RO = WSP(float, OFF_RO); const float* BON = WSP(float, OFF_BON); const float* RO2 = WSP(float, OFF_RO2);
    bf16_t* YB = WSP(bf16_t, OFF_YB) + (size_t)1 * MT * 512;
    const int li = C.lane & 15, g = C.lane >> 4;
    for (int uidx = w0; uidx < rows * 2; uidx += nw) {
        const int r = uidx >> 1, h = (uidx & 1) * 4 + g, c = h * 64 + 4 * li;
        const f32x4 a0 = *(const f32x4*)(RO + (size_t)r * 512 + c), a1 = *(const f32x4*)(RO + ((size_t)MT + r) * 512 + c);
        const f32x4 b0 = *(const f32x4*)(RO2 + (size_t)r * 512 + c), b1 = *(const f32x4*)(RO2 + ((size_t)MT + r) * 512 + c);
        const f32x4 vv = *(const f32x4*)(VV + (size_t)r * 512 + c), gs = *(const f32x4*)(GS + (size_t)r * 512 + c);
        const f32x4 lw = *(const f32x4*)(C.ka->in[I_RWLNW] + l * 512 + c), lb = *(const f32x4*)(C.ka->in[I_RWLNB] + l * 512 + c);
        const float bon = BON[(size_t)r * 8 + h] + BON[((size_t)MT + r) * 8 + h];
        const f32x4 o = (a0 + a1) + (b0 + b1);
        const float mu = row16_sum((o.x + o.y) + (o.z + o.w)) * (1.0f / 64.0f);
        const f32x4 dv = o - mu;
        const float var = row16_sum((dv.x * dv.x + dv.y * dv.y) + (dv.z * dv.z + dv.w * dv.w)) * (1.0f / 64.0f);
        const float rs = rsqrtf(var + RW_GN_EPS);
        const f32x4 y = ((dv * rs) * lw + lb + vv * bon) * gs;
        uint2 w; w.x = pk2(y.x, y.y); w.y = pk2(y.z, y.w);
        *(uint2*)(YB + (size_t)r * 512 + c) = w;
    }
}

typedef float f32x4u __attribute__((ext_vector_type(4), aligned(4)));
__device__ __forceinline__ float swap32_sum(float x) { auto t = __builtin_amdgcn_permlane32_swap(__float_as_uint(x), __float_as_uint(x), false, false); return __uint_as_float(t[0]) + __uint_as_float(t[1]); }
__device__ __forceinline__ f32x16 qk_tile(const bf16_t* Kp  , const bf16x8 (&qf)[4], int r, int h) {
    f32x16 acc;
#pragma unroll
    for (int i = 0; i < 16; ++i) acc[i] = 0.f;
    const bf16_t* p = Kp + (size_t)r * PAW + 8 * h;
#pragma unroll
    for (int s = 0; s < 4; ++s) { const bf16x8 kf = *(const bf16x8*)(p + 16 * s); acc = MFMA32(kf, qf[s], acc); }
    return acc;
}
__device__ __forceinline__ void pv_tile(f32x16 (&o)[2], const bf16_t* VTp  , const f32x16& p, int r, int h) {
#pragma unroll
    for (int s = 0; s < 2; ++s) {
        u32x4 pw; pw.x = pg8::cvt_pk_bf16(p[8 * s + 0], p[8 * s + 1]); pw.y = pg8::cvt_pk_bf16(p[8 * s + 2], p[8 * s + 3]); pw.z = pg8::cvt_pk_bf16(p[8 * s + 4], p[8 * s + 5]); pw.w = pg8::cvt_pk_bf16(p[8 * s + 6], p[8 * s + 7]);
        const bf16x8 pb = __builtin_bit_cast(bf16x8, pw);
#pragma unroll
        for (int blk = 0; blk < 2; ++blk) {
            const bf16_t* vp = VTp + (size_t)(32 * blk + r) * MT + 16 * s + 4 * h;
            const u32x2 lo = *(const u32x2*)vp, hi = *(const u32x2*)(vp + 8);
            u32x4 vw; vw.x = lo.x; vw.y = lo.y; vw.z = hi.x; vw.w = hi.y;
            o[blk] = MFMA32(__builtin_bit_cast(bf16x8, vw), pb, o[blk]);
        }
    }
}
__device__ __forceinline__ void phase_attn(Ctx& C, int l, int w0, int nw) {
    const bf16_t* PA = WSP(bf16_t, OFF_PA); bf16_t* YB = WSP(bf16_t, OFF_YB);
    const bf16_t* VTN = WSP(bf16_t, OFF_VTN); const bf16_t* VTW = WSP(bf16_t, OFF_VTW);
    const float* PB = WSP(float, OFF_PB); const float* MREF = WSP(float, OFF_MREF);
    const int r = C.lane & 31, h = C.lane >> 5;
    constexpr int NJT = 2048 + 64;
    for (int job = w0; job < 2 * NJT; job += nw) {
        const int type = __builtin_amdgcn_readfirstlane(job / NJT), jj = __builtin_amdgcn_readfirstlane(job % NJT), qt = jj >> 3, hd = jj & 7;
        const int q0 = qt * 32;
        const bool lat = qt < 256;
        if (!lat && l == DEPTH - 1) continue;
        const float Mr = MREF[type];
        bf16x8 qf[4];
        { const bf16_t* qp = PA + (size_t)(q0 + r) * PAW + (type == 0 ? 0 : 1536) + hd * 64 + 8 * h;
#pragma unroll
          for (int s = 0; s < 4; ++s) qf[s] = *(const bf16x8*)(qp + 16 * s); }
        f32x16 o[2];
#pragma unroll
        for (int i = 0; i < 16; ++i) { o[0][i] = 0.f; o[1][i] = 0.f; }
        float lsum = 0.f;
        const int kcol = type == 0 ? 512 + hd * 64 : 2048 + (hd >> 2) * 64;
        const bf16_t* VT = type == 0 ? VTN + (size_t)(hd * (MT / 32)) * 2048 : VTW + (size_t)((hd >> 2) * (MT / 32)) * 2048;
        const bf16_t* KT = type == 0 ? WSP(bf16_t, OFF_KTN) + (size_t)(hd * (MT / 32)) * 2048 : WSP(bf16_t, OFF_KTW) + (size_t)((hd >> 2) * (MT / 32)) * 2048;
        const int i_g = qt >> 1, j_g = (qt & 1) * 32 + r;
        int rs = i_g - 4; rs = rs < 0 ? 0 : (rs > 120 ? 120 : rs);
        int cs = j_g - 8; cs = cs < 0 ? 0 : (cs > 48 ? 48 : cs);
        const int dl0 = -4 > -qt ? -4 : -qt, dl1 = 4 < 255 - qt ? 4 : 255 - qt;
        const int n_loc = !lat ? 0 : (type == 0 ? 16 : dl1 - dl0 + 1), nt = n_loc + CTX / 32;
#define ATT_KEY0(t) ((t) >= n_loc ? SEQ + 32 * ((t) - n_loc) : (type == 0 ? (rs + ((t) >> 1)) * 64 + 32 * ((t) & 1) : (qt + dl0 + (t)) * 32))
#define ATT_LOADK(kf, key0) do { const bf16_t* kp_ = KT + (size_t)((key0) >> 5) * 2048 + C.lane * 8; _Pragma("unroll") for (int s = 0; s < 4; ++s) kf[s] = *(const bf16x8*)(kp_ + s * 512); } while (0)
#define ATT_LOADV(vf, key0) do { const bf16_t* vp_ = VT + (size_t)((key0) >> 5) * 2048 + C.lane * 8; _Pragma("unroll") for (int s = 0; s < 2; ++s) _Pragma("unroll") for (int blk = 0; blk < 2; ++blk) vf[s][blk] = *(const u32x4*)(vp_ + (s * 2 + blk) * 512); } while (0)
        bf16x8 kc[4], kn[4]; u32x4 vc[2][2], vn[2][2];
        { const int k0 = ATT_KEY0(0); ATT_LOADK(kc, k0); ATT_LOADV(vc, k0); }
#pragma unroll 1
        for (int t = 0; t < nt; ++t) {
            { const int tn = t + 1 < nt ? t + 1 : t; const int k1 = ATT_KEY0(tn); ATT_LOADK(kn, k1); ATT_LOADV(vn, k1); }
            f32x16 acc;
#pragma unroll
            for (int i = 0; i < 16; ++i) acc[i] = 0.f;
#pragma unroll
            for (int s = 0; s < 4; ++s) acc = MFMA32(kc[s], qf[s], acc);
            f32x16 p;
            if (t >= n_loc) {
#pragma unroll
                for (int reg = 0; reg < 16; ++reg) { p[reg] = __expf(acc[reg] - Mr); lsum += p[reg]; }
            } else if (type == 0) {
                const int a = t >> 1, cc = t & 1;
                const float* brow = PB + (size_t)(hd * 15 + (rs + a - i_g + 7)) * 128 + (32 * cc + 4 * h - j_g + 63);
                const int lo = cs - 32 * cc - 4 * h;
#pragma unroll
                for (int g = 0; g < 4; ++g) {
                    const f32x4u b4 = *(const f32x4u*)(brow + 8 * g);
#pragma unroll
                    for (int q = 0; q < 4; ++q) { const int reg = 4 * g + q; const bool valid = (unsigned)(KOFF(reg) - lo) < 16u;
                        const float e = __expf(acc[reg] + b4[q] - Mr); p[reg] = valid ? e : 0.f; lsum += p[reg]; }
                }
            } else {
                const int dl = dl0 + t;
#pragma unroll
                for (int reg = 0; reg < 16; ++reg) { const int kr = KOFF(reg) + 4 * h; const bool valid = dl == -4 ? (kr >= r) : (dl == 4 ? (kr <= r) : true);
                    const float e = __expf(acc[reg] - Mr); p[reg] = valid ? e : 0.f; lsum += p[reg]; }
            }
#pragma unroll
            for (int s = 0; s < 2; ++s) {
                u32x4 pw; pw.x = pg8::cvt_pk_bf16(p[8 * s + 0], p[8 * s + 1]); pw.y = pg8::cvt_pk_bf16(p[8 * s + 2], p[8 * s + 3]); pw.z = pg8::cvt_pk_bf16(p[8 * s + 4], p[8 * s + 5]); pw.w = pg8::cvt_pk_bf16(p[8 * s + 6], p[8 * s + 7]);
                const bf16x8 pb = __builtin_bit_cast(bf16x8, pw);
#pragma unroll
                for (int blk = 0; blk < 2; ++blk) o[blk] = MFMA32(__builtin_bit_cast(bf16x8, vc[s][blk]), pb, o[blk]);
            }
#pragma unroll
            for (int s = 0; s < 4; ++s) kc[s] = kn[s];
#pragma unroll
            for (int s = 0; s < 2; ++s)
#pragma unroll
                for (int blk = 0; blk < 2; ++blk) vc[s][blk] = vn[s][blk];
        }
#undef ATT_KEY0
#undef ATT_LOADK
#undef ATT_LOADV
        float ltot = swap32_sum(lsum);
        if (type == 1) ltot += __expf(C.ka->in[I_WASINK][l * 8 + hd] - Mr);
        const float inv = 1.0f / ltot;
        bf16_t* yp = YB + (size_t)(2 + type) * MT * 512 + (size_t)(q0 + r) * 512 + hd * 64 + 4 * h;
#pragma unroll
        for (int blk = 0; blk < 2; ++blk)
#pragma unroll
            for (int g = 0; g < 4; ++g) {
                u32x2 w; w.x = pg8::cvt_pk_bf16(o[blk][4 * g] * inv, o[blk][4 * g + 1] * inv); w.y = pg8::cvt_pk_bf16(o[blk][4 * g + 2] * inv, o[blk][4 * g + 3] * inv);
                *(u32x2*)(yp + 32 * blk + 8 * g) = w;
            }
    }
}
__device__ __forceinline__ void phase_attn_tables(Ctx& C, int l, int w0, int nw) {
    const bf16_t* PA = WSP(bf16_t, OFF_PA); bf16_t* VTN = WSP(bf16_t, OFF_VTN); bf16_t* VTW = WSP(bf16_t, OFF_VTW);
    LAS unsigned char* tile = C.lds + C.wave * 9216;
    const int lane = C.lane;
    for (int u = w0; u < 10 * NCH; u += nw) {
        const int hd = u / NCH, tt = u % NCH, t0 = tt * 64;
        const int vcol = hd < 8 ? 1024 + hd * 64 : 2176 + (hd - 8) * 64;
#pragma unroll
        for (int it = 0; it < 8; ++it) { const int row = 8 * it + (lane >> 3), ch = lane & 7;
            *(LAS u32x4*)(tile + row * 144 + ch * 16) = *(const u32x4*)(PA + (size_t)(t0 + row) * PAW + vcol + ch * 8); }
        LDS_WAIT(); asm volatile("" ::: "memory");
        bf16_t* dst = (hd < 8 ? VTN + (size_t)(hd * (MT / 32) + 2 * tt) * 2048 : VTW + (size_t)((hd - 8) * (MT / 32) + 2 * tt) * 2048);
        { const int rr = lane & 31, hh = lane >> 5;
#pragma unroll
          for (int kt2 = 0; kt2 < 2; ++kt2)
#pragma unroll
            for (int s2 = 0; s2 < 2; ++s2)
#pragma unroll
                for (int blk = 0; blk < 2; ++blk) {
                    unsigned e[8];
#pragma unroll
                    for (int j = 0; j < 8; ++j) e[j] = *(const LAS bf16_t*)(tile + (32 * kt2 + 16 * s2 + 8 * (j >> 2) + 4 * hh + (j & 3)) * 144 + 2 * (32 * blk + rr));
                    u32x4 w; w.x = e[0] | (e[1] << 16); w.y = e[2] | (e[3] << 16); w.z = e[4] | (e[5] << 16); w.w = e[6] | (e[7] << 16);
                    *(u32x4*)(dst + (size_t)kt2 * 2048 + ((s2 * 2 + blk) * 64 + lane) * 8) = w;
                }
        }
        LDS_WAIT(); asm volatile("" ::: "memory");
    }
    float* PB = WSP(float, OFF_PB);
    const float* rpb = C.ka->in[I_NARPB] + (size_t)l * 8 * 15 * 31;
    for (int idx = w0 * 64 + lane; idx < 8 * 15 * 128; idx += nw * 64) { const int x = idx & 127, hr = idx >> 7; PB[idx] = (x >= 48 && x < 79) ? rpb[hr * 31 + x - 48] : 0.f; }
    if (w0 == 0) {
        float mb = 0.f;
        for (int i = lane; i < 8 * 15 * 31; i += 64) mb = fmaxf(mb, fabsf(rpb[i]));
        mb = wave_max(mb);
        const float nq = wave_max(fabsf(C.ka->in[I_NAQN][l * 64 + lane])), nk = wave_max(fabsf(C.ka->in[I_NAKN][l * 64 + lane]));
        const float wq = wave_max(fabsf(C.ka->in[I_WAQN][l * 64 + lane])), wk = wave_max(fabsf(C.ka->in[I_WAKN][l * 64 + lane]));
        const float sk = wave_max(lane < 8 ? C.ka->in[I_WASINK][l * 8 + lane] : -1e30f);
        if (lane == 0) { float* M = WSP(float, OFF_MREF); M[0] = 8.08f * nq * nk + mb; M[1] = fmaxf(8.08f * wq * wk, sk); }
    }
}

__device__ __forceinline__ void phase_combine(Ctx& C, int row_lo, int row_hi) {
    const bf16_t* PROJ = WSP(bf16_t, OFF_P32); bf16_t* MG = WSP(bf16_t, OFF_H);
    const size_t n8 = (size_t)(row_hi - row_lo) * D / 8;
    for (size_t i = (size_t)C.bid * NT + C.tid; i < n8; i += (size_t)C.G * NT) {
        const size_t r = row_lo + i / (D / 8), c8 = i % (D / 8);
        float a[8];
#pragma unroll
        for (int j = 0; j < 8; ++j) a[j] = 0.f;
#pragma unroll
        for (int g = 0; g < 4; ++g) {
            const u32x4 w = *(const u32x4*)(PROJ + r * GLW + g * D + c8 * 8);
            a[0] += bf2f(w.x & 0xffffu); a[1] += bf2f(w.x >> 16); a[2] += bf2f(w.y & 0xffffu); a[3] += bf2f(w.y >> 16);
            a[4] += bf2f(w.z & 0xffffu); a[5] += bf2f(w.z >> 16); a[6] += bf2f(w.w & 0xffffu); a[7] += bf2f(w.w >> 16);
        }
        u32x4 o; o.x = pk2(a[0], a[1]); o.y = pk2(a[2], a[3]); o.z = pk2(a[4], a[5]); o.w = pk2(a[6], a[7]);
        *(u32x4*)(MG + r * D + c8 * 8) = o;
    }
}

constexpr int PH_PRO = 2, PH_PER_LAYER = 14, N_PHASES = PH_PRO + DEPTH * PH_PER_LAYER;

__global__ void __launch_bounds__(NT, 2) mk_fwd(Args args) {
    extern __shared__ __attribute__((aligned(16))) unsigned char lds_raw[];
    Ctx C;
    C.lds = (LAS unsigned char*)lds_raw;
    C.tid = threadIdx.x; C.lane = C.tid & 63; C.wave = __builtin_amdgcn_readfirstlane(C.tid >> 6);
    C.bid = blockIdx.x; C.G = gridDim.x;
    C.ka = (const Args __attribute__((address_space(4)))*)__builtin_amdgcn_kernarg_segment_ptr(); C.out = args.out; C.ws = args.ws;
    volatile LAS unsigned* MISC = (volatile LAS unsigned*)(C.lds + MISC_OFF);
    for (int u = C.tid; u < (LDS_BYTES - RING_BYTES) / 4; u += NT) ((LAS unsigned*)(C.lds + RING_BYTES))[u] = 0u;
    __syncthreads();
    const int lo = args.ph_lo, hi = args.ph_hi;
    XcdBarrier bar; bar.bar = WSP(unsigned, OFF_CTL) + 4096; bar.x = 0; bar.st = nullptr;
    const bool multi = (hi - lo) > 1;
    if (multi) bar = xcd_barrier_post(WSP(unsigned, OFF_CTL) + 4096, MISC + 8);
#ifndef PH_MASK
#define PH_MASK 0xFFFF
#endif
#ifndef PRO_MASK
#define PRO_MASK 3
#endif
#define IN(k) (lo <= (k) && (k) < hi)
#define LEN(j) (((PH_MASK) >> (j)) & 1)
#define SEAM(k) do { if (IN(k) && IN((k) + 1)) xcd_barrier(bar); } while (0)

    if ((PRO_MASK & 1) && IN(0)) { relaunder(C); phase_convert(C, 0, 127, C.bid, C.G); phase_ada_partial(C); } SEAM(0);
    if ((PRO_MASK & 2) && IN(1)) { relaunder(C); phase_ada_reduce(C); } SEAM(1);

    const bool TS = (DEPTH == 2) && (C.G == 256) && multi;
#pragma unroll
    for (int l = 0; l < DEPTH; ++l) {
        const int pb = PH_PRO + l * PH_PER_LAYER;
        if (LEN(0) && IN(pb + 0)) { relaunder(C); if (l > 0) { if (TS) phase_convert(C, l, 16 | 32 | 64, C.bid, C.G, CV_O_IN + CV_Q_IN, CV_N); else phase_convert(C, l, 127 - 21, C.bid, C.G); } phase_norm(C, l, C.ka->in[I_NF1] + (size_t)l * D, 0, l > 0 ? 22 : 0, MT, l == 0 ? 1 : 0); } SEAM(pb + 0);
        if (LEN(1) && IN(pb + 1)) { relaunder(C);
            pg8::Gemm g = pg8::mkgemm(WSP(bf16_t, OFF_H), WSP(bf16_t, OFF_WI1));
            pg8::StaticOrder S; S.init(MT, 2 * DFF, C.G, C.bid);
            pg8::EpiSwiGLU E{WSP(bf16_t, OFF_G)};
            pg8::gemm_phase<pg8::EpiSwiGLU, true, true, pg8::StaticOrder, D, D, D, 0>(C.lds, g, S, E, C.tid);
            if (PROBE_MODE == 3) { pg8::gemm_phase<pg8::EpiSwiGLU, true, true, pg8::StaticOrder, D, D, D, 0>(C.lds, g, S, E, C.tid); }
            if (TS && l == 1 && C.bid >= 172) { relaunder(C); __syncthreads(); phase_convert(C, l, 2, C.bid - 172, 84, CV_O_WI2, CV_O_WI2 + CV_Q_WI2); }
        } SEAM(pb + 1);
        if (LEN(2) && IN(pb + 2)) { relaunder(C);
            { pg8::Gemm g = pg8::mkgemm(WSP(bf16_t, OFF_G), WSP(bf16_t, OFF_WO1));
              pg8::StaticOrder S; S.init(SEQ, D, C.G, C.bid);
              pg8::EpiResid<true> E{WSP(float, OFF_X), mod_ptr(C, l, 0, 2), mod_ptr(C, l, 1, 2), nullptr, l == 0 ? C.ka->in[I_X] : WSP(float, OFF_X)};
              pg8::gemm_phase<pg8::EpiResid<true>, true, true, pg8::StaticOrder, DFF, DFF, DFF, 0>(C.lds, g, S, E, C.tid); }
            { relaunder(C); pg8::Gemm g = pg8::mkgemm(WSP(bf16_t, OFF_G), WSP(bf16_t, OFF_WO1));
              pg8::SplitOrder S{SEQ / 256, D / 256, 22, C.G, C.bid};
              pg8::EpiPart<true> E{WSP(float, OFF_P32), mod_ptr(C, l, 1, 2)};
              pg8::gemm_phase<pg8::EpiPart<true>, true, true, pg8::SplitOrder, 256, DFF, DFF, 256>(C.lds, g, S, E, C.tid); }
        } SEAM(pb + 2);
        if (LEN(3) && IN(pb + 3)) { relaunder(C); phase_norm(C, l, C.ka->in[I_NMIX] + (size_t)l * D, 3, 22, MT, l == 0 ? 2 : 0); } SEAM(pb + 3);
        if (LEN(4) && IN(pb + 4)) { relaunder(C);
            pg8::Gemm g = pg8::mkgemm(WSP(bf16_t, OFF_H), WSP(bf16_t, OFF_WIN));
            pg8::StaticOrder S; S.init(MT, PTOT, C.G, C.bid);
            pg8::EpiWin E{WSP(float, OFF_P32), WSP(bf16_t, OFF_PA), WSP(bf16_t, OFF_GL), 0};
            pg8::gemm_phase<pg8::EpiWin, true, true, pg8::StaticOrder, D, D, D, 0>(C.lds, g, S, E, C.tid);
            if (PROBE_MODE == 3) { pg8::gemm_phase<pg8::EpiWin, true, true, pg8::StaticOrder, D, D, D, 0>(C.lds, g, S, E, C.tid); }
            if (TS && C.bid >= 188) { relaunder(C); __syncthreads();
                if (l == 0) phase_convert(C, 1, 1, C.bid - 188, 68, CV_O_WI1, CV_O_WI1 + CV_Q_WI1);
                else { phase_convert(C, 1, 2, C.bid - 188, 68, CV_O_WI2 + CV_Q_WI2, CV_O_WI2 + CV_WI); phase_convert(C, 1, 8, C.bid - 188, 68, CV_O_WO2, CV_O_WO2 + CV_WO); } }
        } SEAM(pb + 4);
        if (LEN(5) && IN(pb + 5)) { relaunder(C);
            phase_rw_prep(C, l, C.bid, C.G);
            __syncthreads();
            phase_attn_prep(C, l, C.bid * NWAVES + C.wave, C.G * NWAVES);
            phase_attn_tables(C, l, C.bid * NWAVES + C.wave, C.G * NWAVES);
            if (PROBE_MODE == 1) phase_attn_tables(C, l, C.bid * NWAVES + C.wave, C.G * NWAVES);
            __syncthreads();
            phase_hg_A(C, l, C.bid, C.G);
            if (PROBE_MODE == 1) phase_hg_A(C, l, C.bid, C.G);
        } SEAM(pb + 5);
        if (LEN(6) && IN(pb + 6)) { relaunder(C);
            if (C.G >= 256) {
                if (C.bid < RW_NJOBS) phase_rw_scan(C, C.bid, RW_NJOBS);
                else { const int b = C.bid - RW_NJOBS, n = C.G - RW_NJOBS; phase_hg_B(C, b, n); phase_attn(C, l, b * NWAVES + C.wave, n * NWAVES);
                    if (l + 1 < DEPTH) { __syncthreads();
                        if (TS) { phase_convert(C, l + 1, 1, b, n, CV_O_WI1 + CV_Q_WI1, CV_O_WI1 + CV_WI); phase_convert(C, l + 1, 4, b, n, CV_O_WO1, CV_O_WO1 + CV_WO); }
                        else phase_convert(C, l + 1, 21, b, n); }
                    if (PROBE_MODE == 11) { phase_hg_B(C, b, n); phase_attn(C, l, b * NWAVES + C.wave, n * NWAVES); }
                    if (PROBE_MODE == 12) { phase_attn(C, l, b * NWAVES + C.wave, n * NWAVES); } if (PROBE_MODE == 13) { phase_hg_B(C, b, n); } }
            } else {
                phase_rw_scan(C, C.bid, C.G); phase_hg_B(C, C.bid, C.G); phase_attn(C, l, C.bid * NWAVES + C.wave, C.G * NWAVES);
                if (l + 1 < DEPTH) { __syncthreads(); phase_convert(C, l + 1, 21, C.bid, C.G); }
            }
        } SEAM(pb + 6);
        if (LEN(7) && IN(pb + 7)) { relaunder(C); phase_hg_C(C, l, C.bid, C.G, l == DEPTH - 1 ? SEQ / 64 : NCH);
            if (l < DEPTH - 1 && C.G == 256) { if (C.bid >= 16) phase_rw_finish(C, l, (C.bid - 16) * NWAVES + C.wave, (C.G - 16) * NWAVES, MT); }
            else phase_rw_finish(C, l, C.bid * NWAVES + C.wave, C.G * NWAVES, l == DEPTH - 1 ? SEQ : MT);
        } SEAM(pb + 7);
        if (LEN(8) && IN(pb + 8)) { relaunder(C);
            { pg8::Gemm g = pg8::mkgemm(WSP(bf16_t, OFF_YB), WSP(bf16_t, OFF_WBR)); g.a_kgs = (size_t)MT * 512 * 2;
              pg8::StaticOrder S; S.init(SEQ, D, C.G, C.bid);
              pg8::EpiMergeF E{WSP(bf16_t, OFF_GL), WSP(bf16_t, OFF_H)};
              pg8::gemm_phase<pg8::EpiMergeF, true, true, pg8::StaticOrder, 4 * 512, 512, 4 * 512, 0, 8>(C.lds, g, S, E, C.tid);
              if (PROBE_MODE == 4) { pg8::gemm_phase<pg8::EpiMergeF, true, true, pg8::StaticOrder, 4 * 512, 512, 4 * 512, 0, 8>(C.lds, g, S, E, C.tid); } }
            if (l < DEPTH - 1) { relaunder(C);
              pg8::Gemm g = pg8::mkgemm(WSP(bf16_t, OFF_YB), WSP(bf16_t, OFF_WBR)); g.a_div = 8; g.a_gstride = (size_t)MT * 512; g.b_mod = 8; g.b_gcol = 512;
              pg8::SplitOrder S{SEQ / 256, 32, 1, C.G, C.bid};
              pg8::EpiMerge E{WSP(bf16_t, OFF_GL), WSP(bf16_t, OFF_P32)};
              pg8::gemm_phase<pg8::EpiMerge, true, true, pg8::SplitOrder, 512, 512, 4 * 512, 0>(C.lds, g, S, E, C.tid); }
        }
        if (l < DEPTH - 1) { SEAM(pb + 8); }
        if (l < DEPTH - 1) { if (LEN(9) && IN(pb + 9)) { relaunder(C); phase_combine(C, SEQ, MT); } }
        SEAM(pb + 9);
        if (LEN(10) && IN(pb + 10)) { relaunder(C);
            { pg8::Gemm g = pg8::mkgemm(WSP(bf16_t, OFF_H), WSP(bf16_t, OFF_WOUT));
              pg8::StaticOrder S; S.init(SEQ, D, C.G, C.bid);
              pg8::EpiResid<false> E{WSP(float, OFF_X), mod_ptr(C, l, 0, 5), mod_ptr(C, l, 1, 5), nullptr, WSP(float, OFF_X)};
              pg8::gemm_phase<pg8::EpiResid<false>, true, true, pg8::StaticOrder, D, D, D, 0>(C.lds, g, S, E, C.tid); }
            if (l < DEPTH - 1) { relaunder(C);
              pg8::Gemm g = pg8::mkgemm(WSP(bf16_t, OFF_H), WSP(bf16_t, OFF_WOUT));
              pg8::SplitOrder S{SEQ / 256, D / 256, 8, C.G, C.bid};
              pg8::EpiPart<false> E{WSP(float, OFF_P32), mod_ptr(C, l, 1, 5)};
              pg8::gemm_phase<pg8::EpiPart<false>, true, true, pg8::SplitOrder, 256, D, D, 256>(C.lds, g, S, E, C.tid); }
        } SEAM(pb + 10);
        if (LEN(11) && IN(pb + 11)) { relaunder(C); phase_norm(C, l, C.ka->in[I_NF2] + (size_t)l * D, 6, l < DEPTH - 1 ? 8 : 0, l == DEPTH - 1 ? SEQ : MT, 0); } SEAM(pb + 11);
        if (LEN(12) && IN(pb + 12)) { relaunder(C);
            pg8::Gemm g = pg8::mkgemm(WSP(bf16_t, OFF_H), WSP(bf16_t, OFF_WI2));
            pg8::StaticOrder S; S.init(l == DEPTH - 1 ? SEQ : MT, 2 * DFF, C.G, C.bid);
            pg8::EpiSwiGLU E{WSP(bf16_t, OFF_G)};
            pg8::gemm_phase<pg8::EpiSwiGLU, true, true, pg8::StaticOrder, D, D, D, 0>(C.lds, g, S, E, C.tid);
            if (PROBE_MODE == 3) { pg8::gemm_phase<pg8::EpiSwiGLU, true, true, pg8::StaticOrder, D, D, D, 0>(C.lds, g, S, E, C.tid); }
            if (TS && l == 0 && C.bid >= 172) { relaunder(C); __syncthreads(); phase_convert(C, 1, 16, C.bid - 172, 84, CV_O_IN, CV_O_IN + CV_Q_IN); }
        } SEAM(pb + 12);
        if (LEN(13) && IN(pb + 13)) { relaunder(C);
            { pg8::Gemm g = pg8::mkgemm(WSP(bf16_t, OFF_G), WSP(bf16_t, OFF_WO2));
              pg8::StaticOrder S; S.init(SEQ, D, C.G, C.bid);
              pg8::EpiResid<true> E{WSP(float, OFF_X), mod_ptr(C, l, 0, 8), mod_ptr(C, l, 1, 8), l == DEPTH - 1 ? C.out : nullptr, WSP(float, OFF_X)};
              pg8::gemm_phase<pg8::EpiResid<true>, true, true, pg8::StaticOrder, DFF, DFF, DFF, 0>(C.lds, g, S, E, C.tid); }
            if (l < DEPTH - 1) { relaunder(C);
              pg8::Gemm g = pg8::mkgemm(WSP(bf16_t, OFF_G), WSP(bf16_t, OFF_WO2));
              pg8::SplitOrder S{SEQ / 256, D / 256, 22, C.G, C.bid};
              pg8::EpiPart<true> E{WSP(float, OFF_P32), mod_ptr(C, l, 1, 8)};
              pg8::gemm_phase<pg8::EpiPart<true>, true, true, pg8::SplitOrder, 256, DFF, DFF, 256>(C.lds, g, S, E, C.tid); }
        } SEAM(pb + 13);
    }
#undef IN
#undef SEAM
}

extern "C" void kernel_launch(void* const* d_in, const int* in_sizes, int n_in, void* d_out, int out_size, void* d_ws, size_t ws_size, hipStream_t stream) {
    static int grid = 0;
    if (grid == 0) {
        if (n_in != N_IN || out_size != SEQ * D || ws_size < WS_END) { fprintf(stderr, "kernel_launch: unexpected shapes (n_in %d out %d ws %zu)\n", n_in, out_size, ws_size); grid = -1; return; }
        int dev = 0, cus = 0;
        if (hipGetDevice(&dev) != hipSuccess || hipDeviceGetAttribute(&cus, hipDeviceAttributeMultiprocessorCount, dev) != hipSuccess) { grid = -1; return; }
        if (hipFuncSetAttribute((const void*)mk_fwd, hipFuncAttributeMaxDynamicSharedMemorySize, LDS_BYTES) != hipSuccess) { fprintf(stderr, "kernel_launch: hipFuncSetAttribute failed\n"); grid = -1; return; }
        (void)hipGetLastError();
        grid = cus;
    }
    if (grid < 0) return;
    (void)hipMemsetAsync((char*)d_ws + OFF_CTL, 0, CTL_BYTES, stream);
    Args a{};
    for (int i = 0; i < N_IN; ++i) a.in[i] = (const float*)d_in[i];
    a.out = (float*)d_out; a.ws = (unsigned char*)d_ws;
#if MK_ONE_LAUNCH
    a.ph_lo = 0; a.ph_hi = N_PHASES;
    hipLaunchKernelGGL(mk_fwd, dim3(grid), dim3(NT), LDS_BYTES, stream, a);
#else
    for (int ph = 0; ph < N_PHASES; ++ph) {
        a.ph_lo = ph; a.ph_hi = ph + 1;
        hipLaunchKernelGGL(mk_fwd, dim3(grid), dim3(NT), LDS_BYTES, stream, a);
    }
#endif
}
```

Before: 5.152 ms.

## Prefetch operands across mixer phases and split context-row norm into block-parallel pass

Several unrelated latency-hiding changes land together. The RWKV prep now loads the raw token-shift rows once into registers and reuses them. The HGRN kernels hoist gate, input, q, gate-value and state loads ahead of barriers, and the RWKV finish loop software-pipelines its loads one unit ahead. The RWKV chunk MFMA sequence is reordered with split accumulators so conversion overlaps the MFMAs, and the s_nop padding is removed. Context-row RMSNorm with split-K partial reduction moves to a new per-block routine where all waves share each row, and attention prep is shifted to other blocks so it overlaps the RWKV prep. The extra register arrays raise register pressure, which could lower occupancy.

```diff
diff --git a/kernel.hip b/kernel.hip
--- a/kernel.hip
+++ b/kernel.hip
@@ -68,6 +68,9 @@
 __device__ __forceinline__ float bf2f(unsigned b) { return __uint_as_float(b << 16); }
 __device__ __forceinline__ unsigned f2bf(float f) { unsigned u = __float_as_uint(f); return (u + 0x7fffu + ((u >> 16) & 1u)) >> 16; }
 __device__ __forceinline__ unsigned pk2(float lo, float hi) { return f2bf(lo) | (f2bf(hi) << 16); }
+typedef __bf16 bf16x2v __attribute__((ext_vector_type(2)));
+typedef float f32x2v __attribute__((ext_vector_type(2)));
+__device__ __forceinline__ unsigned cvt_pk_v(float lo, float hi) { const f32x2v v = {lo, hi}; return __builtin_bit_cast(unsigned, __builtin_convertvector(v, bf16x2v)); }
 __device__ __forceinline__ float wave_sum(float v) {
 #pragma unroll
     for (int o = 1; o < 64; o <<= 1) v += __shfl_xor(v, o);
@@ -588,6 +591,38 @@
     }
 }
 
+__device__ __forceinline__ float wave_sum_fast(float x);
+__device__ __forceinline__ void phase_norm_ctx(Ctx& C, int l, const float* gw, int shift_idx, int nparts, int src) {
+    float* X = WSP(float, OFF_X); bf16_t* H = WSP(bf16_t, OFF_H); const float* PART = WSP(float, OFF_P32);
+    LAS float* red = (LAS float*)(C.lds + 135168);
+    const float* sh = mod_ptr(C, l, 1, shift_idx); const float* sc = mod_ptr(C, l, 1, shift_idx + 1);
+    for (int rr = C.bid; rr < CTX; rr += C.G) {
+        const int r = SEQ + rr, col = C.wave * 256 + C.lane * 4;
+        f32x4 v = src == 0 ? *(const f32x4*)(X + (size_t)r * D + col) : *(const f32x4*)(C.ka->in[I_CTX] + (size_t)rr * D + col);
+        if (nparts > 0) {
+            for (int k0 = 0; k0 < nparts; k0 += 11) {
+                f32x4 p[11];
+#pragma unroll
+                for (int j = 0; j < 11; ++j) { const int ks = k0 + j < nparts ? k0 + j : k0; p[j] = *(const f32x4*)(PART + ((size_t)ks * 256 + rr) * D + col); }
+#pragma unroll
+                for (int j = 0; j < 11; ++j) if (k0 + j < nparts) v += p[j];
+            }
+            *(f32x4*)(X + (size_t)r * D + col) = v;
+        }
+        const float ss = wave_sum_fast((v.x * v.x + v.y * v.y) + (v.z * v.z + v.w * v.w));
+        __syncthreads();
+        if (C.lane == 0) red[C.wave] = ss;
+        __syncthreads();
+        float tot = 0.f;
+#pragma unroll
+        for (int w = 0; w < 8; ++w) tot += red[w];
+        const float rstd = rsqrtf(tot * (1.0f / D) + EPS);
+        const f32x4 y = (v * rstd) * (*(const f32x4*)(gw + col)) * (*(const f32x4*)(sc + col) + 1.0f) + *(const f32x4*)(sh + col);
+        u32x2 w; w.x = pk2(y.x, y.y); w.y = pk2(y.z, y.w);
+        *(u32x2*)(H + (size_t)r * D + col) = w;
+    }
+}
+
 __device__ __forceinline__ float xrow_sum(float x) {
     auto s = __builtin_amdgcn_permlane16_swap(__float_as_uint(x), __float_as_uint(x), false, false);
     x = __uint_as_float(s[0]) + __uint_as_float(s[1]);
@@ -612,6 +647,14 @@
         const int r0 = grp * TB;
         const bool hp0 = (r0 != 0 && r0 != SEQ), hnl = (r0 + TB != SEQ && r0 + TB != MT);
         __syncthreads();
+        float raw[3][TB + 2];
+        { int c_ = C.tid; asm volatile("" : "+v"(c_));
+#pragma unroll
+          for (int q = 0; q < 3; ++q) { const float* pc = P + (size_t)r0 * P32W + RW_OFF + q * 512 + c_;
+              raw[q][0] = hp0 ? pc[-(long)P32W] : 0.f;
+#pragma unroll
+              for (int t = 0; t < TB; ++t) raw[q][t + 1] = pc[(size_t)t * P32W];
+              raw[q][TB + 1] = hnl ? pc[(size_t)TB * P32W] : 0.f; } }
         { int c_ = C.tid; asm volatile("" : "+v"(c_)); const int c = c_;
         if (c < 128) {
             const int col = 2048 + (c < 64 ? d * 64 + c : 128 + d * 64 + (c - 64));
@@ -644,19 +687,16 @@
         {
             int ln_ = C.lane; asm volatile("" : "+v"(ln_));
             const int lane = ln_, e = ln_, c = h * 64 + ln_;
+            const float zb = C.ka->in[I_RWW0][(l * 2 + d) * 512 + c], ab = C.ka->in[I_RWA0][(l * 2 + d) * 512 + c];
             float xr[TB], xk[TB], xv[TB], kkn[TB];
 #pragma unroll
             for (int q = 0; q < 3; ++q) {
                 const int col = q * 512 + c;
                 const float t0 = taps[col], t1 = taps[RWC + col], t2 = taps[2 * RWC + col];
-                const float* pc = P + (size_t)r0 * P32W + RW_OFF + col;
-                float prev = hp0 ? pc[-(long)P32W] : 0.f, cur = pc[0];
 #pragma unroll
                 for (int t = 0; t < TB; ++t) {
-                    const float nxt = (t + 1 < TB || hnl) ? pc[(size_t)(t + 1) * P32W] : 0.f;
-                    const float v = t0 * prev + t1 * cur + t2 * nxt;
+                    const float v = t0 * raw[q][t] + t1 * raw[q][t + 1] + t2 * raw[q][t + 2];
                     if (q == 0) xr[t] = v; else if (q == 1) xk[t] = v; else { xv[t] = v; if (d == 0) VV[(size_t)(r0 + t) * 512 + c] = v; }
-                    prev = cur; cur = nxt;
                 }
             }
 #pragma unroll
@@ -687,7 +727,6 @@
                         }
                     }
                     WAVE_LDS_FENCE();
-                    const float zb = C.ka->in[I_RWW0][(l * 2 + d) * 512 + c], ab = C.ka->in[I_RWA0][(l * 2 + d) * 512 + c];
 #pragma unroll
                     for (int t = 0; t < TB; ++t) { z[t] = zb + ZB[t * 64 + e]; az[t] = ab + ZB[(16 + t) * 64 + e]; }
                     WAVE_LDS_FENCE();
@@ -924,13 +963,17 @@
     return e1 / (e0 + e1);
 }
 struct HgThread { float lc[16], kd[16]; float tot[4]; };
-__device__ __forceinline__ void hg_gates(Ctx& C, int l, int d, int h, int tc, int k, int J, LAS float* TOT, HgThread& T) {
+__device__ __forceinline__ void hg_gate_loads(Ctx& C, int d, int h, int tc, int k, int J, float (&fr)[16]) {
     const float* P = WSP(float, OFF_P32);
+#pragma unroll
+    for (int i = 0; i < 16; ++i) fr[i] = P[(size_t)(64 * tc + 16 * J + i) * P32W + 512 + d * 512 + h * 128 + k];
+}
+__device__ __forceinline__ void hg_gates(Ctx& C, int l, int d, int h, int tc, int k, int J, LAS float* TOT, HgThread& T, const float (&frv)[16]) {
     const float lb = hg_lb(C, l, d, h * 128 + k);
     float gg[16];
 #pragma unroll
     for (int i = 0; i < 16; ++i) {
-        const float fr = P[(size_t)(64 * tc + 16 * J + i) * P32W + 512 + d * 512 + h * 128 + k];
+        const float fr = frv[i];
         const float f = lb + (1.0f - lb) * sigmoidf_(fr);
         gg[i] = __logf(f); T.kd[i] = 1.0f - f;
     }
@@ -976,7 +1019,12 @@
         if (C.tid == 0) nxt = (int)atomicAdd(ctr, 1u);
         const int d = u / (4 * NCH), h = (u / NCH) % 4, c = u % NCH;
         const int tc = d == 0 ? (c + NCH - 4) % NCH : NCH - 1 - c;
-        HgThread T; hg_gates(C, l, d, h, tc, k, J, TOT, T);
+        float xi[16];
+        { const float* P = WSP(float, OFF_P32);
+#pragma unroll
+          for (int i = 0; i < 16; ++i) xi[i] = P[(size_t)(64 * tc + 16 * J + i) * P32W + 1536 + h * 128 + k]; }
+        float frv[16]; hg_gate_loads(C, d, h, tc, k, J, frv);
+        HgThread T; hg_gates(C, l, d, h, tc, k, J, TOT, T, frv);
         float rest = 0.f;
 #pragma unroll
         for (int m = 0; m < 4; ++m) if (d == 0 ? (m >= J) : (m <= J)) rest += T.tot[m];
@@ -987,7 +1035,10 @@
           w0.x = pk2(kh[0], kh[1]); w0.y = pk2(kh[2], kh[3]); w0.z = pk2(kh[4], kh[5]); w0.w = pk2(kh[6], kh[7]);
           w1.x = pk2(kh[8], kh[9]); w1.y = pk2(kh[10], kh[11]); w1.z = pk2(kh[12], kh[13]); w1.w = pk2(kh[14], kh[15]);
           *(LAS u32x4*)(KT + k * 144 + J * 32) = w0; *(LAS u32x4*)(KT + k * 144 + J * 32 + 16) = w1; }
-        hg_it(C, h, tc, k, J, IT);
+        { u32x4 w0, w1;
+          w0.x = pk2(xi[0], xi[1]); w0.y = pk2(xi[2], xi[3]); w0.z = pk2(xi[4], xi[5]); w0.w = pk2(xi[6], xi[7]);
+          w1.x = pk2(xi[8], xi[9]); w1.y = pk2(xi[10], xi[11]); w1.z = pk2(xi[12], xi[13]); w1.w = pk2(xi[14], xi[15]);
+          *(LAS u32x4*)(IT + k * 144 + J * 32) = w0; *(LAS u32x4*)(IT + k * 144 + J * 32 + 16) = w1; }
         if (J == 0) HGD[(size_t)((d * 4 + h) * NCH + c) * 128 + k] = __expf((T.tot[0] + T.tot[1]) + (T.tot[2] + T.tot[3]));
         __syncthreads();
         const int r = C.lane & 31, hh = C.lane >> 5, vb = C.wave >> 1;
@@ -1040,15 +1091,28 @@
         f32x4 oT[4];
 #pragma unroll
         for (int i = 0; i < 4; ++i) oT[i] = (f32x4){0.f, 0.f, 0.f, 0.f};
+        hg_it(C, h, tc, k, J, IT);
+        f32x4 gvp[4];
+#pragma unroll
+        for (int vb = 0; vb < 4; ++vb) gvp[vb] = *(const f32x4*)(P + (size_t)(64 * tc + 16 * I + tl) * P32W + 2048 + h * 128 + 16 * (4 * vh + vb) + 4 * qd);
+        float fr0[16], fr1[16];
+        hg_gate_loads(C, 0, h, tc, k, J, fr0); hg_gate_loads(C, 1, h, tc, k, J, fr1);
+        float qv[16];
+#pragma unroll
+        for (int i = 0; i < 16; ++i) qv[i] = P[(size_t)(64 * tc + 16 * J + i) * P32W + h * 128 + k];
 #pragma unroll 1
         for (int d = 0; d < 2; ++d) {
             const int cd = d == 0 ? (tc + 4) % NCH : NCH - 1 - tc;
+            bf16x8 spf[4][4];
+            { const bf16_t* sp0 = SPT + (size_t)((d * 4 + h) * NCH + cd) * 16384;
+#pragma unroll
+              for (int ks = 0; ks < 4; ++ks)
+#pragma unroll
+                  for (int vb = 0; vb < 4; ++vb) spf[ks][vb] = *(const bf16x8*)(sp0 + (size_t)(16 * (4 * vh + vb) + tl) * 128 + ks * 32 + qd * 8); }
             __syncthreads();
             {
-                HgThread T; hg_gates(C, l, d, h, tc, k, J, TOT, T);
-                float qv[16];
-#pragma unroll
-                for (int i = 0; i < 16; ++i) qv[i] = P[(size_t)(64 * tc + 16 * J + i) * P32W + h * 128 + k];
+                HgThread T;
+                if (d == 0) hg_gates(C, l, 0, h, tc, k, J, TOT, T, fr0); else hg_gates(C, l, 1, h, tc, k, J, TOT, T, fr1);
 #pragma unroll
                 for (int i = 0; i < 16; ++i) *(LAS bf16_t*)(KS + (16 * J + i) * 272 + 2 * k) = (bf16_t)f2bf(T.kd[i] * __expf(fminf(-T.lc[i], 80.f)));
 #pragma unroll
@@ -1060,7 +1124,6 @@
 #pragma unroll
                     for (int i = 0; i < 16; ++i) *(LAS bf16_t*)(QJ + (Jp * 64 + 16 * J + i) * 272 + 2 * k) = (bf16_t)f2bf(qv[i] * __expf(T.lc[i] + Pj));
                 }
-                hg_it(C, h, tc, k, J, IT);
             }
             __syncthreads();
             u32x2 att[4];
@@ -1096,16 +1159,12 @@
                     oT[vb] = MFMA16(__builtin_bit_cast(bf16x8, aw), bf, oT[vb]);
                 }
             }
-            const bf16_t* sp = SPT + (size_t)((d * 4 + h) * NCH + cd) * 16384;
             const int Je = d == 0 ? 0 : 3;
 #pragma unroll
             for (int ks = 0; ks < 4; ++ks) {
                 const bf16x8 bf = *(const LAS bf16x8*)(QJ + (Je * 64 + 16 * I + tl) * 272 + ks * 64 + qd * 16);
 #pragma unroll
-                for (int vb = 0; vb < 4; ++vb) {
-                    const bf16x8 af = *(const bf16x8*)(sp + (size_t)(16 * (4 * vh + vb) + tl) * 128 + ks * 32 + qd * 8);
-                    oT[vb] = MFMA16(af, bf, oT[vb]);
-                }
+                for (int vb = 0; vb < 4; ++vb) oT[vb] = MFMA16(spf[ks][vb], bf, oT[vb]);
             }
         }
         float ss = 0.f;
@@ -1121,7 +1180,7 @@
         for (int vb = 0; vb < 4; ++vb) {
             const int v0 = 16 * (4 * vh + vb) + 4 * qd;
             const f32x4 nw = *(const f32x4*)(C.ka->in[I_HGNORM] + l * 512 + h * 128 + v0);
-            const f32x4 gv = *(const f32x4*)(P + (size_t)row * P32W + 2048 + h * 128 + v0);
+            const f32x4 gv = gvp[vb];
             u32x2 w; w.x = pg8::cvt_pk_bf16(oT[vb][0] * rstd * nw.x * siluf_(gv.x), oT[vb][1] * rstd * nw.y * siluf_(gv.y));
             w.y = pg8::cvt_pk_bf16(oT[vb][2] * rstd * nw.z * siluf_(gv.z), oT[vb][3] * rstd * nw.w * siluf_(gv.w));
             *(u32x2*)(YB + (size_t)row * 512 + h * 128 + v0) = w;
@@ -1178,26 +1237,25 @@
 #define RW_LG(s2_) *(const LAS bf16x8*)(sln_ + 8192 + ((s2_) * 64 + lane) * 16)
 #define RW_LH(kb_) *(const LAS f32x4*)(sln_ + 10240 + ((kb_) * 64 + lane) * 16)
 #define RW_LM(kb_, s2_) *(const LAS bf16x8*)(sln_ + (((kb_) * 2 + (s2_)) * 64 + lane) * 16)
+#define RW_CVT(s2_) do { u32x4 w; w.x = cvt_pk_v(acc[2 * (s2_)][0], acc[2 * (s2_)][1]); w.y = cvt_pk_v(acc[2 * (s2_)][2], acc[2 * (s2_)][3]); w.z = cvt_pk_v(acc[2 * (s2_) + 1][0], acc[2 * (s2_) + 1][1]); w.w = cvt_pk_v(acc[2 * (s2_) + 1][2], acc[2 * (s2_) + 1][3]); bfr[s2_] = __builtin_bit_cast(bf16x8, w); } while (0)
 #define RW_COMPUTE(R, RN, cc_) do { \
                 bf16x8 bfr[2]; \
-                asm volatile("s_nop 7\n\ts_nop 7" ::: "memory"); \
-                _Pragma("unroll") for (int s2 = 0; s2 < 2; ++s2) { u32x4 w; w.x = pg8::cvt_pk_bf16(acc[2 * s2][0], acc[2 * s2][1]); w.y = pg8::cvt_pk_bf16(acc[2 * s2][2], acc[2 * s2][3]); w.z = pg8::cvt_pk_bf16(acc[2 * s2 + 1][0], acc[2 * s2 + 1][1]); w.w = pg8::cvt_pk_bf16(acc[2 * s2 + 1][2], acc[2 * s2 + 1][3]); \
-                    bfr[s2] = __builtin_bit_cast(bf16x8, w); } \
+                RW_CVT(0); \
                 const int rc = d == 0 ? ((cc_) + RW_NCK - 16) % RW_NCK : RW_NCK - 1 - (cc_); \
                 float* rop = rop0 + (size_t)rc * (16 * 512); \
                 const LAS unsigned char* sln_ = slot + (((cc_) + 1 < RW_NCK ? (cc_) + 1 : RW_NCK - 1) % RW_RING) * RW_SLOT; \
-                f32x4 oacc = {0.f, 0.f, 0.f, 0.f}; \
+                f32x4 oacc = {0.f, 0.f, 0.f, 0.f}; f32x4 a0, a1, a2, a3; \
                 RW_SB(); \
-                oacc = MFMA16(R.g[0], bfr[0], oacc);           RN.g[0] = RW_LG(0);    RN.g[1] = RW_LG(1);    RW_SB(); \
-                oacc = MFMA16(R.g[1], bfr[1], oacc);           RN.m[0][0] = RW_LM(0, 0); RN.m[0][1] = RW_LM(0, 1); RW_SB(); \
-                acc[0] = MFMA16(R.m[0][0], bfr[0], R.h[0]);    RN.h[0] = RW_LH(0);    RN.m[1][0] = RW_LM(1, 0); RW_SB(); \
-                acc[1] = MFMA16(R.m[1][0], bfr[0], R.h[1]);    RN.m[1][1] = RW_LM(1, 1); RN.h[1] = RW_LH(1);    RW_SB(); \
-                acc[2] = MFMA16(R.m[2][0], bfr[0], R.h[2]);    RN.m[2][0] = RW_LM(2, 0); RN.m[2][1] = RW_LM(2, 1); RW_SB(); \
-                acc[3] = MFMA16(R.m[3][0], bfr[0], R.h[3]);    RN.h[2] = RW_LH(2);    RN.m[3][0] = RW_LM(3, 0); RW_SB(); \
-                acc[0] = MFMA16(R.m[0][1], bfr[1], acc[0]);    RN.m[3][1] = RW_LM(3, 1); RN.h[3] = RW_LH(3);    RW_SB(); \
-                acc[1] = MFMA16(R.m[1][1], bfr[1], acc[1]);    rop[0] = oacc[0]; rop[rstep] = oacc[1];           RW_SB(); \
-                acc[2] = MFMA16(R.m[2][1], bfr[1], acc[2]);    rop[2 * rstep] = oacc[2]; rop[3 * rstep] = oacc[3]; RW_SB(); \
-                acc[3] = MFMA16(R.m[3][1], bfr[1], acc[3]); \
+                oacc = MFMA16(R.g[0], bfr[0], oacc);           RW_CVT(1);                                        RW_SB(); \
+                a0 = MFMA16(R.m[0][0], bfr[0], R.h[0]);        RN.g[0] = RW_LG(0);    RN.g[1] = RW_LG(1);    RW_SB(); \
+                a1 = MFMA16(R.m[1][0], bfr[0], R.h[1]);        RN.m[0][0] = RW_LM(0, 0); RN.m[0][1] = RW_LM(0, 1); RW_SB(); \
+                a2 = MFMA16(R.m[2][0], bfr[0], R.h[2]);        RN.h[0] = RW_LH(0);    RN.m[1][0] = RW_LM(1, 0); RW_SB(); \
+                a3 = MFMA16(R.m[3][0], bfr[0], R.h[3]);        RN.m[1][1] = RW_LM(1, 1); RN.h[1] = RW_LH(1);    RW_SB(); \
+                oacc = MFMA16(R.g[1], bfr[1], oacc);           RN.m[2][0] = RW_LM(2, 0); RN.m[2][1] = RW_LM(2, 1); RW_SB(); \
+                acc[0] = MFMA16(R.m[0][1], bfr[1], a0);        RN.h[2] = RW_LH(2);    RN.m[3][0] = RW_LM(3, 0); RW_SB(); \
+                acc[1] = MFMA16(R.m[1][1], bfr[1], a1);        RN.m[3][1] = RW_LM(3, 1); RN.h[3] = RW_LH(3);    RW_SB(); \
+                acc[2] = MFMA16(R.m[2][1], bfr[1], a2);        rop[0] = oacc[0]; rop[rstep] = oacc[1];           RW_SB(); \
+                acc[3] = MFMA16(R.m[3][1], bfr[1], a3);        rop[2 * rstep] = oacc[2]; rop[3 * rstep] = oacc[3]; \
                 RW_SB(); \
                 RW_BAR(); } while (0)
             static_assert(RW_NCK % 2 == 0, "two chunks per trip");
@@ -1206,6 +1264,7 @@
 #pragma unroll 1
             for (int cc = 0; cc < RW_NCK; cc += 2) { RW_COMPUTE(RA, RB, cc); RW_COMPUTE(RB, RA, cc + 1); }
 #undef RW_COMPUTE
+#undef RW_CVT
 #undef RW_SB
 #undef RW_LG
 #undef RW_LH
@@ -1218,25 +1277,37 @@
 #undef RW_PIECE
     }
 }
+struct FinIn { f32x4 a0, a1, b0, b1, vv, gs; float bon; };
+__device__ __forceinline__ void rw_finish_load(FinIn& F, const float* RO, const float* RO2, const float* VV, const float* GS, const float* BON, int uidx, int g, int li) {
+    const int r = uidx >> 1, h = (uidx & 1) * 4 + g, c = h * 64 + 4 * li;
+    F.a0 = *(const f32x4*)(RO + (size_t)r * 512 + c); F.a1 = *(const f32x4*)(RO + ((size_t)MT + r) * 512 + c);
+    F.b0 = *(const f32x4*)(RO2 + (size_t)r * 512 + c); F.b1 = *(const f32x4*)(RO2 + ((size_t)MT + r) * 512 + c);
+    F.vv = *(const f32x4*)(VV + (size_t)r * 512 + c); F.gs = *(const f32x4*)(GS + (size_t)r * 512 + c);
+    F.bon = BON[(size_t)r * 8 + h] + BON[((size_t)MT + r) * 8 + h];
+}
 __device__ __forceinline__ void phase_rw_finish(Ctx& C, int l, int w0, int nw, int rows) {
     const float* VV = WSP(float, OFF_VV); const float* GS = WSP(float, OFF_GS); const float* RO = WSP(float, OFF_RO); const float* BON = WSP(float, OFF_BON); const float* RO2 = WSP(float, OFF_RO2);
     bf16_t* YB = WSP(bf16_t, OFF_YB) + (size_t)1 * MT * 512;
     const int li = C.lane & 15, g = C.lane >> 4;
-    for (int uidx = w0; uidx < rows * 2; uidx += nw) {
+    const int nu = rows * 2;
+    int uidx = w0;
+    FinIn F;
+    if (uidx < nu) rw_finish_load(F, RO, RO2, VV, GS, BON, uidx, g, li);
+    while (uidx < nu) {
+        const int un = uidx + nw;
+        FinIn Fn = F;
+        if (un < nu) rw_finish_load(Fn, RO, RO2, VV, GS, BON, un, g, li);
         const int r = uidx >> 1, h = (uidx & 1) * 4 + g, c = h * 64 + 4 * li;
-        const f32x4 a0 = *(const f32x4*)(RO + (size_t)r * 512 + c), a1 = *(const f32x4*)(RO + ((size_t)MT + r) * 512 + c);
-        const f32x4 b0 = *(const f32x4*)(RO2 + (size_t)r * 512 + c), b1 = *(const f32x4*)(RO2 + ((size_t)MT + r) * 512 + c);
-        const f32x4 vv = *(const f32x4*)(VV + (size_t)r * 512 + c), gs = *(const f32x4*)(GS + (size_t)r * 512 + c);
         const f32x4 lw = *(const f32x4*)(C.ka->in[I_RWLNW] + l * 512 + c), lb = *(const f32x4*)(C.ka->in[I_RWLNB] + l * 512 + c);
-        const float bon = BON[(size_t)r * 8 + h] + BON[((size_t)MT + r) * 8 + h];
-        const f32x4 o = (a0 + a1) + (b0 + b1);
+        const f32x4 o = (F.a0 + F.a1) + (F.b0 + F.b1);
         const float mu = row16_sum((o.x + o.y) + (o.z + o.w)) * (1.0f / 64.0f);
         const f32x4 dv = o - mu;
         const float var = row16_sum((dv.x * dv.x + dv.y * dv.y) + (dv.z * dv.z + dv.w * dv.w)) * (1.0f / 64.0f);
         const float rs = rsqrtf(var + RW_GN_EPS);
-        const f32x4 y = ((dv * rs) * lw + lb + vv * bon) * gs;
+        const f32x4 y = ((dv * rs) * lw + lb + F.vv * F.bon) * F.gs;
         uint2 w; w.x = pk2(y.x, y.y); w.y = pk2(y.z, y.w);
         *(uint2*)(YB + (size_t)r * 512 + c) = w;
+        F = Fn; uidx = un;
     }
 }
 
@@ -1361,7 +1432,7 @@
     const bf16_t* PA = WSP(bf16_t, OFF_PA); bf16_t* VTN = WSP(bf16_t, OFF_VTN); bf16_t* VTW = WSP(bf16_t, OFF_VTW);
     LAS unsigned char* tile = C.lds + C.wave * 9216;
     const int lane = C.lane;
-    for (int u = w0; u < 10 * NCH; u += nw) {
+    for (int u = nw - 1 - w0; u < 10 * NCH; u += nw) {
         const int hd = u / NCH, tt = u % NCH, t0 = tt * 64;
         const int vcol = hd < 8 ? 1024 + hd * 64 : 2176 + (hd - 8) * 64;
 #pragma unroll
@@ -1387,9 +1458,10 @@
     }
     float* PB = WSP(float, OFF_PB);
     const float* rpb = C.ka->in[I_NARPB] + (size_t)l * 8 * 15 * 31;
-    for (int idx = w0 * 64 + lane; idx < 8 * 15 * 128; idx += nw * 64) { const int x = idx & 127, hr = idx >> 7; PB[idx] = (x >= 48 && x < 79) ? rpb[hr * 31 + x - 48] : 0.f; }
-    if (w0 == 0) {
+    for (int idx = (nw - 1 - w0) * 64 + lane; idx < 8 * 15 * 128; idx += nw * 64) { const int x = idx & 127, hr = idx >> 7; PB[idx] = (x >= 48 && x < 79) ? rpb[hr * 31 + x - 48] : 0.f; }
+    if (w0 == nw - NWAVES) {
         float mb = 0.f;
+#pragma unroll 15
         for (int i = lane; i < 8 * 15 * 31; i += 64) mb = fmaxf(mb, fabsf(rpb[i]));
         mb = wave_max(mb);
         const float nq = wave_max(fabsf(C.ka->in[I_NAQN][l * 64 + lane])), nk = wave_max(fabsf(C.ka->in[I_NAKN][l * 64 + lane]));
@@ -1451,7 +1523,7 @@
 #pragma unroll
     for (int l = 0; l < DEPTH; ++l) {
         const int pb = PH_PRO + l * PH_PER_LAYER;
-        if (LEN(0) && IN(pb + 0)) { relaunder(C); if (l > 0) { if (TS) phase_convert(C, l, 16 | 32 | 64, C.bid, C.G, CV_O_IN + CV_Q_IN, CV_N); else phase_convert(C, l, 127 - 21, C.bid, C.G); } phase_norm(C, l, C.ka->in[I_NF1] + (size_t)l * D, 0, l > 0 ? 22 : 0, MT, l == 0 ? 1 : 0); } SEAM(pb + 0);
+        if (LEN(0) && IN(pb + 0)) { relaunder(C); if (l > 0) { if (TS) phase_convert(C, l, 16 | 32 | 64, C.bid, C.G, CV_O_IN + CV_Q_IN, CV_N); else phase_convert(C, l, 127 - 21, C.bid, C.G); } phase_norm(C, l, C.ka->in[I_NF1] + (size_t)l * D, 0, 0, SEQ, l == 0 ? 1 : 0); phase_norm_ctx(C, l, C.ka->in[I_NF1] + (size_t)l * D, 0, l > 0 ? 22 : 0, l == 0 ? 1 : 0); } SEAM(pb + 0);
         if (LEN(1) && IN(pb + 1)) { relaunder(C);
             pg8::Gemm g = pg8::mkgemm(WSP(bf16_t, OFF_H), WSP(bf16_t, OFF_WI1));
             pg8::StaticOrder S; S.init(MT, 2 * DFF, C.G, C.bid);
@@ -1470,7 +1542,7 @@
               pg8::EpiPart<true> E{WSP(float, OFF_P32), mod_ptr(C, l, 1, 2)};
               pg8::gemm_phase<pg8::EpiPart<true>, true, true, pg8::SplitOrder, 256, DFF, DFF, 256>(C.lds, g, S, E, C.tid); }
         } SEAM(pb + 2);
-        if (LEN(3) && IN(pb + 3)) { relaunder(C); phase_norm(C, l, C.ka->in[I_NMIX] + (size_t)l * D, 3, 22, MT, l == 0 ? 2 : 0); } SEAM(pb + 3);
+        if (LEN(3) && IN(pb + 3)) { relaunder(C); phase_norm(C, l, C.ka->in[I_NMIX] + (size_t)l * D, 3, 0, SEQ, 0); phase_norm_ctx(C, l, C.ka->in[I_NMIX] + (size_t)l * D, 3, 22, l == 0 ? 2 : 0); } SEAM(pb + 3);
         if (LEN(4) && IN(pb + 4)) { relaunder(C);
             pg8::Gemm g = pg8::mkgemm(WSP(bf16_t, OFF_H), WSP(bf16_t, OFF_WIN));
             pg8::StaticOrder S; S.init(MT, PTOT, C.G, C.bid);
@@ -1484,7 +1556,8 @@
         if (LEN(5) && IN(pb + 5)) { relaunder(C);
             phase_rw_prep(C, l, C.bid, C.G);
             __syncthreads();
-            phase_attn_prep(C, l, C.bid * NWAVES + C.wave, C.G * NWAVES);
+            if (C.G == 256) { if (C.bid >= 32) phase_attn_prep(C, l, (C.bid - 32) * NWAVES + C.wave, (C.G - 32) * NWAVES); }
+            else phase_attn_prep(C, l, C.bid * NWAVES + C.wave, C.G * NWAVES);
             phase_attn_tables(C, l, C.bid * NWAVES + C.wave, C.G * NWAVES);
             if (PROBE_MODE == 1) phase_attn_tables(C, l, C.bid * NWAVES + C.wave, C.G * NWAVES);
             __syncthreads();
@@ -1535,7 +1608,7 @@
               pg8::EpiPart<false> E{WSP(float, OFF_P32), mod_ptr(C, l, 1, 5)};
               pg8::gemm_phase<pg8::EpiPart<false>, true, true, pg8::SplitOrder, 256, D, D, 256>(C.lds, g, S, E, C.tid); }
         } SEAM(pb + 10);
-        if (LEN(11) && IN(pb + 11)) { relaunder(C); phase_norm(C, l, C.ka->in[I_NF2] + (size_t)l * D, 6, l < DEPTH - 1 ? 8 : 0, l == DEPTH - 1 ? SEQ : MT, 0); } SEAM(pb + 11);
+        if (LEN(11) && IN(pb + 11)) { relaunder(C); phase_norm(C, l, C.ka->in[I_NF2] + (size_t)l * D, 6, 0, SEQ, 0); if (l < DEPTH - 1) phase_norm_ctx(C, l, C.ka->in[I_NF2] + (size_t)l * D, 6, 8, 0); } SEAM(pb + 11);
         if (LEN(12) && IN(pb + 12)) { relaunder(C);
             pg8::Gemm g = pg8::mkgemm(WSP(bf16_t, OFF_H), WSP(bf16_t, OFF_WI2));
             pg8::StaticOrder S; S.init(l == DEPTH - 1 ? SEQ : MT, 2 * DFF, C.G, C.bid);
```

Result: faster. 4.958 ms (median of 2 runs) (-3.8%).
